# Performance work log

Measured on AMD Instinct MI355X. Metric: run time of the kernel, lower is better.

Reference implementation:

```python
"""One inference step of a hybrid autoregressive decoder (DEPTH layers) for two request groups sharing the same weights.

Per layer (pre-RMSNorm, plain residual adds):
  u = rmsnorm(x)
  x = x + W_o( sig(u Wg_a) * (NSA(u) W_oa) + sig(u Wg_b) * (DSA(u) W_ob) )   # parallel gated branches
  x = x + MemCrossAttn(rmsnorm(x), rmsnorm(mem))                            # 4 heads, 256 memory tokens
  x = x + ConvFFN(rmsnorm(x))                                                # causal depthwise conv width 3
final RMSNorm.
  NSA: 16 query heads (dim 64), 2 KV groups; branches: compressed blocks (len 32, stride 16, MLP summaries),
       top-16 selected blocks of 64 tokens (gathered), sliding window 512 (banded); per-head sigmoid branch gates.
  DSA: 8 query heads (dim 128), one shared K/V head; indexer with 16 heads (dim 64);
       each query keeps min(256, L/4) keys by indexer score and attends over the gathered keys.
  Partial rotary (theta 500000) on the first quarter of each head dim (NSA select/window, DSA attention and indexer).

Inputs:
  x_prompt (BATCH, SEQ, D_MODEL), x_sample (DEC_BATCH, DEC_SEQ, D_MODEL), mem_prompt (BATCH, 256, D_MODEL)
  cache_nsa_kv (DEPTH, POOL, PAGE_SIZE, 4, 2, 64)  paged rows [k_cmp, v_cmp, k_slc, v_slc]
  state_nsa_win (DEPTH, DEC_BATCH, min(512, PAST_LEN), 2, 2, 64)  last window rows [k_win, v_win]
  cache_dsa_kv (DEPTH, POOL, PAGE_SIZE, 320)  paged rows [k (128) | v (128) | indexer key (64)]
  cache_mem_kv (DEPTH, DEC_BATCH, 256, 2, 4, 128)  memory keys/values
  state_conv (DEPTH, DEC_BATCH, 2, 2*D_FF)  last two up-projected rows of the ConvFFN
  page_table (DEC_BATCH, PAST_LEN // PAGE_SIZE) int32, followed by the weights.
Returns the tuple:
  (y_prompt (BATCH, SEQ, D_MODEL), y_sample (DEC_BATCH, DEC_SEQ, D_MODEL),
   nsa_kv_prompt (DEPTH, BATCH, SEQ, 4, 2, 64), nsa_kv_sample (DEPTH, DEC_BATCH, DEC_SEQ, 4, 2, 64),
   nsa_win_prompt (DEPTH, BATCH, min(512, SEQ), 2, 2, 64), nsa_win_sample (DEPTH, DEC_BATCH, min(512, PAST_LEN), 2, 2, 64),
   dsa_kv_prompt (DEPTH, BATCH, SEQ, 320), dsa_kv_sample (DEPTH, DEC_BATCH, DEC_SEQ, 320),
   mem_kv_prompt (DEPTH, BATCH, 256, 2, 4, 128),
   conv_prompt (DEPTH, BATCH, 2, 2*D_FF), conv_sample (DEPTH, DEC_BATCH, 2, 2*D_FF))
"""
import jax
import jax.numpy as jnp
from jax import lax

D_MODEL = 2048
BATCH = 2
SEQ = 4096
DEPTH = 1
DEC_BATCH = 32
DEC_SEQ = 4
PAST_LEN = 8192
PAGE_SIZE = 128

N_HEADS_A = 16
HEAD_DIM_A = 64
KV_GROUPS_A = 2
CMP_BLOCK = 32
CMP_STRIDE = 16
CMP_HIDDEN = 256
SLC_BLOCK = 64
N_SELECT = 16
WINDOW = 512
N_HEADS_B = 8
HEAD_DIM_B = 128
IDX_HEADS = 16
IDX_DIM = 64
DSA_TOPK = 256
MEM_TOKENS = 256
MEM_HEADS = 4
MEM_HEAD_DIM = 128
D_FF = 5632
CONV_WIDTH = 3
ROPE_THETA = 500000.0
ROT_FRACTION = 4
Q_BLOCK = 128
EPS = 1e-6

KV_A = KV_GROUPS_A * HEAD_DIM_A
CMP_PER_SLC = SLC_BLOCK // CMP_STRIDE
DSA_ROW = 2 * HEAD_DIM_B + IDX_DIM
IN_SIZES = (N_HEADS_A * HEAD_DIM_A, 6 * KV_A, 3 * N_HEADS_A, N_HEADS_B * HEAD_DIM_B, 2 * HEAD_DIM_B,
            IDX_HEADS * IDX_DIM, IDX_DIM, IDX_HEADS, 2 * D_MODEL)
IN_OFFSETS = tuple(sum(IN_SIZES[:i + 1]) for i in range(len(IN_SIZES) - 1))
D_IN = sum(IN_SIZES)


def rmsnorm(x, g):
    xf = x.astype(jnp.float32)
    y = xf * lax.rsqrt(jnp.mean(xf * xf, axis=-1, keepdims=True) + EPS)
    return (y * g.astype(jnp.float32)).astype(x.dtype)


def rope_partial(x, pos):
    d = x.shape[-1]
    rot = d // ROT_FRACTION
    half = rot // 2
    inv = ROPE_THETA ** (-jnp.arange(half, dtype=jnp.float32) / half)
    ang = pos.astype(jnp.float32)[:, None] * inv[None, :]
    ang = ang.reshape((ang.shape[0],) + (1,) * (x.ndim - 3) + (half,))
    cos = jnp.cos(ang).astype(x.dtype)
    sin = jnp.sin(ang).astype(x.dtype)
    x1 = x[..., :half]
    x2 = x[..., half:rot]
    return jnp.concatenate([x1 * cos - x2 * sin, x2 * cos + x1 * sin, x[..., rot:]], axis=-1)


def masked_softmax(s, mask):
    s = jnp.where(mask, s, -jnp.inf)
    m = jnp.max(s, axis=-1, keepdims=True)
    m = jnp.where(jnp.isfinite(m), m, 0.0)
    e = jnp.exp(s - m)
    return e / jnp.maximum(jnp.sum(e, axis=-1, keepdims=True), 1e-30)


def pad_rows(a, n):
    return jnp.pad(a, [(0, 0), (0, n - a.shape[1])] + [(0, 0)] * (a.ndim - 2))


def gather_pages(pool, page_table):
    pages = pool[page_table]
    return pages.reshape((pages.shape[0], pages.shape[1] * pages.shape[2]) + pages.shape[3:])


def compress(raw, pe, w1, b1, w2):
    b, n, g, d = raw.shape
    nc = -(-n // CMP_STRIDE)
    ratio = CMP_BLOCK // CMP_STRIDE
    chunks = pad_rows(raw, (nc + ratio - 1) * CMP_STRIDE).reshape(b, nc + ratio - 1, CMP_STRIDE, g, d)
    blocks = jnp.concatenate([chunks[:, j:j + nc] for j in range(ratio)], axis=2) + pe[:, None, :]
    flat = jnp.swapaxes(blocks, 2, 3).reshape(b, nc, g, CMP_BLOCK * d)
    return jax.nn.gelu(flat @ w1 + b1) @ w2


def project(xn, w_in, pos):
    b, t, _ = xn.shape
    qa, kva, ga, qb, kvb, qi, ki, wi, gm = jnp.split(xn @ w_in, IN_OFFSETS, axis=-1)
    qa = qa.reshape(b, t, N_HEADS_A, HEAD_DIM_A)
    kva = kva.reshape(b, t, 6, KV_GROUPS_A, HEAD_DIM_A)
    kvb = kvb.reshape(b, t, 2, HEAD_DIM_B)
    gm = jax.nn.sigmoid(gm.reshape(b, t, 2, D_MODEL))
    return {
        'q_cmp': qa, 'q_rot': rope_partial(qa, pos),
        'k_cmp': kva[:, :, 0], 'v_cmp': kva[:, :, 1],
        'k_slc': rope_partial(kva[:, :, 2], pos), 'v_slc': kva[:, :, 3],
        'k_win': rope_partial(kva[:, :, 4], pos), 'v_win': kva[:, :, 5],
        'g_nsa': jax.nn.sigmoid(ga.reshape(b, t, 3, N_HEADS_A)),
        'q_b': rope_partial(qb.reshape(b, t, N_HEADS_B, HEAD_DIM_B), pos),
        'k_b': rope_partial(kvb[:, :, 0], pos), 'v_b': kvb[:, :, 1],
        'q_idx': rope_partial(qi.reshape(b, t, IDX_HEADS, IDX_DIM), pos),
        'k_idx': rope_partial(ki, pos), 'w_idx': wi,
        'g_a': gm[:, :, 0], 'g_b': gm[:, :, 1],
    }


def nsa_global(q_c, q_r, qpos, kc, vc, ks, vs):
    b, t, h, d = q_c.shape
    g = kc.shape[2]
    hpg = h // g
    nc = kc.shape[1]
    scale = d ** -0.5
    s = jnp.einsum('btghd,bngd->btghn', q_c.reshape(b, t, g, hpg, d), kc).astype(jnp.float32) * scale
    blk_last = jnp.arange(nc, dtype=jnp.int32) * CMP_STRIDE + (CMP_BLOCK - 1)
    p = masked_softmax(s, (blk_last[None, :] <= qpos[:, None])[None, :, None, None, :])
    o_cmp = jnp.einsum('btghn,bngd->btghd', p.astype(vc.dtype), vc)
    ns = ks.shape[1] // SLC_BLOCK
    imp = jnp.pad(p.sum(axis=3), ((0, 0), (0, 0), (0, 0), (0, ns * CMP_PER_SLC - nc)))
    imp = imp.reshape(b, t, g, ns, CMP_PER_SLC)
    score = imp.sum(-1) + jnp.pad(imp[..., -1], ((0, 0), (0, 0), (0, 0), (1, 0)))[..., :ns]
    blk = jnp.arange(ns, dtype=jnp.int32)[None, :]
    cur = (qpos // SLC_BLOCK)[:, None]
    visible = blk * SLC_BLOCK <= qpos[:, None]
    forced = (blk == 0) | (blk == cur) | (blk == cur - 1)
    score = jnp.where(forced[None, :, None, :], jnp.inf, jnp.where(visible[None, :, None, :], score, -jnp.inf))
    _, sel = lax.top_k(score, min(N_SELECT, ns))
    tok = (sel[..., None] * SLC_BLOCK + jnp.arange(SLC_BLOCK, dtype=jnp.int32)).reshape(b, t, g, -1)
    bi = jnp.arange(b)[:, None, None, None]
    gi = jnp.arange(g)[None, None, :, None]
    kg = ks[bi, tok, gi]
    vg = vs[bi, tok, gi]
    s2 = jnp.einsum('btghd,btgmd->btghm', q_r.reshape(b, t, g, hpg, d), kg).astype(jnp.float32) * scale
    p2 = masked_softmax(s2, (tok <= qpos[None, :, None, None])[:, :, :, None, :])
    o_slc = jnp.einsum('btghm,btgmd->btghd', p2.astype(vg.dtype), vg)
    return o_cmp.reshape(b, t, h, d), o_slc.reshape(b, t, h, d)


def window_attend(q, k, v, qpos, kpos):
    b, t, h, d = q.shape
    g = k.shape[2]
    s = jnp.einsum('btghd,bkgd->btghk', q.reshape(b, t, g, h // g, d), k).astype(jnp.float32) * d ** -0.5
    dist = qpos[:, None] - kpos[None, :]
    mask = (dist >= 0) & (dist < WINDOW) & (kpos >= 0)[None, :]
    p = masked_softmax(s, mask[None, :, None, None, :])
    return jnp.einsum('btghk,bkgd->btghd', p.astype(v.dtype), v).reshape(b, t, h, d)


def dsa_attend(q, q_idx, w_idx, qpos, k, v, k_idx, n_keep):
    b, t, h, d = q.shape
    n = k.shape[1]
    dots = jnp.einsum('bthd,bsd->bths', q_idx, k_idx).astype(jnp.float32) * IDX_DIM ** -0.5
    score = jnp.einsum('bth,bths->bts', w_idx.astype(jnp.float32) * IDX_HEADS ** -0.5, jax.nn.relu(dots))
    vis = jnp.arange(n, dtype=jnp.int32)[None, :] <= qpos[:, None]
    _, idx = lax.top_k(jnp.where(vis[None], score, -jnp.inf), n_keep)
    bi = jnp.arange(b)[:, None, None]
    kg = k[bi, idx]
    vg = v[bi, idx]
    s = jnp.einsum('bthd,btkd->bthk', q, kg).astype(jnp.float32) * d ** -0.5
    p = masked_softmax(s, (idx <= qpos[None, :, None])[:, :, None, :])
    return jnp.einsum('bthk,btkd->bthd', p.astype(vg.dtype), vg)


def nsa_combine(g, o_cmp, o_slc, o_win):
    return g[:, :, 0, :, None] * o_cmp + g[:, :, 1, :, None] * o_slc + g[:, :, 2, :, None] * o_win


def merge_branches(o_nsa, o_dsa, g_a, g_b, w_oa, w_ob, w_o):
    b, t = o_nsa.shape[:2]
    ya = o_nsa.reshape(b, t, -1) @ w_oa
    yb = o_dsa.reshape(b, t, -1) @ w_ob
    return (g_a * ya + g_b * yb) @ w_o


def mixer_prompt(xn, w_in, cmp_pe, cmp_w1, cmp_b1, cmp_w2, w_oa, w_ob, w_o):
    b, s, _ = xn.shape
    pos = jnp.arange(s, dtype=jnp.int32)
    p = project(xn, w_in, pos)
    kc = compress(p['k_cmp'], cmp_pe[0], cmp_w1[0], cmp_b1[0], cmp_w2[0])
    vc = compress(p['v_cmp'], cmp_pe[1], cmp_w1[1], cmp_b1[1], cmp_w2[1])
    n_rows = -(-s // SLC_BLOCK) * SLC_BLOCK
    ks = pad_rows(p['k_slc'], n_rows)
    vs = pad_rows(p['v_slc'], n_rows)
    nb = s // Q_BLOCK
    nback = -(-WINDOW // Q_BLOCK)

    def band(a):
        ap = jnp.pad(a, [(0, 0), (nback * Q_BLOCK, 0)] + [(0, 0)] * (a.ndim - 2))
        ap = ap.reshape((b, nb + nback, Q_BLOCK) + a.shape[2:])
        return jnp.moveaxis(jnp.concatenate([ap[:, j:j + nb] for j in range(nback + 1)], axis=2), 1, 0)

    kpos_p = jnp.arange(-nback * Q_BLOCK, s, dtype=jnp.int32).reshape(nb + nback, Q_BLOCK)
    kpos_band = jnp.concatenate([kpos_p[j:j + nb] for j in range(nback + 1)], axis=1)
    n_keep = min(DSA_TOPK, s // 4)

    def blocks(a):
        return jnp.moveaxis(a.reshape((b, nb, Q_BLOCK) + a.shape[2:]), 1, 0)

    def block_fn(xs):
        qc, qr, g, qb, qi, wi, kw, vw, qpos, kpos = xs
        o_cmp, o_slc = nsa_global(qc, qr, qpos, kc, vc, ks, vs)
        o_win = window_attend(qr, kw, vw, qpos, kpos)
        o_dsa = dsa_attend(qb, qi, wi, qpos, p['k_b'], p['v_b'], p['k_idx'], n_keep)
        return nsa_combine(g, o_cmp, o_slc, o_win), o_dsa

    xs = (blocks(p['q_cmp']), blocks(p['q_rot']), blocks(p['g_nsa']), blocks(p['q_b']), blocks(p['q_idx']),
          blocks(p['w_idx']), band(p['k_win']), band(p['v_win']), pos.reshape(nb, Q_BLOCK), kpos_band)
    o_nsa, o_dsa = lax.map(block_fn, xs)

    def unblock(a):
        return jnp.moveaxis(a, 0, 1).reshape((b, s) + a.shape[3:])

    y = merge_branches(unblock(o_nsa), unblock(o_dsa), p['g_a'], p['g_b'], w_oa, w_ob, w_o)
    nsa_rows = jnp.stack([p['k_cmp'], p['v_cmp'], p['k_slc'], p['v_slc']], axis=2)
    win_state = jnp.stack([p['k_win'], p['v_win']], axis=2)[:, -min(WINDOW, s):]
    dsa_rows = jnp.concatenate([p['k_b'], p['v_b'], p['k_idx']], axis=-1)
    return y, nsa_rows, win_state, dsa_rows


def mixer_sample(xn, cache_nsa, win_buf, cache_dsa, page_table, w_in, cmp_pe, cmp_w1, cmp_b1, cmp_w2,
                 w_oa, w_ob, w_o):
    b, t, _ = xn.shape
    pos = PAST_LEN + jnp.arange(t, dtype=jnp.int32)
    p = project(xn, w_in, pos)
    nsa_rows = jnp.stack([p['k_cmp'], p['v_cmp'], p['k_slc'], p['v_slc']], axis=2)
    full = jnp.concatenate([gather_pages(cache_nsa, page_table), nsa_rows], axis=1)
    n_keys = full.shape[1]
    kc = compress(full[:, :, 0], cmp_pe[0], cmp_w1[0], cmp_b1[0], cmp_w2[0])
    vc = compress(full[:, :, 1], cmp_pe[1], cmp_w1[1], cmp_b1[1], cmp_w2[1])
    n_rows = -(-n_keys // SLC_BLOCK) * SLC_BLOCK
    o_cmp, o_slc = nsa_global(p['q_cmp'], p['q_rot'], pos, kc, vc,
                              pad_rows(full[:, :, 2], n_rows), pad_rows(full[:, :, 3], n_rows))
    w_len = win_buf.shape[1]
    win_all = jnp.concatenate([win_buf, jnp.stack([p['k_win'], p['v_win']], axis=2)], axis=1)
    kpos = jnp.concatenate([PAST_LEN - w_len + jnp.arange(w_len, dtype=jnp.int32), pos])
    o_win = window_attend(p['q_rot'], win_all[:, :, 0], win_all[:, :, 1], pos, kpos)
    dsa_rows = jnp.concatenate([p['k_b'], p['v_b'], p['k_idx']], axis=-1)
    dfull = jnp.concatenate([gather_pages(cache_dsa, page_table), dsa_rows], axis=1)
    o_dsa = dsa_attend(p['q_b'], p['q_idx'], p['w_idx'], pos, dfull[..., :HEAD_DIM_B],
                       dfull[..., HEAD_DIM_B:2 * HEAD_DIM_B], dfull[..., 2 * HEAD_DIM_B:], min(DSA_TOPK, n_keys // 4))
    y = merge_branches(nsa_combine(p['g_nsa'], o_cmp, o_slc, o_win), o_dsa, p['g_a'], p['g_b'], w_oa, w_ob, w_o)
    return y, nsa_rows, win_all[:, -w_len:], dsa_rows


def mem_kv(mem, g, w_kv):
    b, m, _ = mem.shape
    return (rmsnorm(mem, g) @ w_kv).reshape(b, m, 2, MEM_HEADS, MEM_HEAD_DIM)


def mem_attend(hn, kv, w_q, w_o):
    b, t, _ = hn.shape
    q = (hn @ w_q).reshape(b, t, MEM_HEADS, MEM_HEAD_DIM)
    s = jnp.einsum('bthd,bmhd->bthm', q, kv[:, :, 0]).astype(jnp.float32) * MEM_HEAD_DIM ** -0.5
    p = jax.nn.softmax(s, axis=-1).astype(kv.dtype)
    o = jnp.einsum('bthm,bmhd->bthd', p, kv[:, :, 1])
    return o.reshape(b, t, -1) @ w_o


def conv_ffn(hn, prev, w_up, conv_w, conv_b, w_down):
    t = hn.shape[1]
    ext = jnp.concatenate([prev, hn @ w_up], axis=1)
    c = conv_b + sum(ext[:, j:j + t] * conv_w[j] for j in range(CONV_WIDTH))
    gate, up = jnp.split(c, 2, axis=-1)
    return (jax.nn.silu(gate) * up) @ w_down, ext[:, t:]


def setup_inputs(seed: int = 0) -> dict:
    key = jax.random.key(seed)
    ks = jax.random.split(key, 27)
    n_pages = PAST_LEN // PAGE_SIZE
    used = DEC_BATCH * n_pages
    pool = (5 * used + 3) // 4
    w_len = min(WINDOW, PAST_LEN)

    def nrm(k, shape, scale=1.0):
        return jax.random.normal(k, shape, jnp.float32) * scale

    return {
        'x_prompt': nrm(ks[0], (BATCH, SEQ, D_MODEL)),
        'x_sample': nrm(ks[1], (DEC_BATCH, DEC_SEQ, D_MODEL)),
        'mem_prompt': nrm(ks[2], (BATCH, MEM_TOKENS, D_MODEL)),
        'cache_nsa_kv': nrm(ks[3], (DEPTH, pool, PAGE_SIZE, 4, KV_GROUPS_A, HEAD_DIM_A)),
        'state_nsa_win': nrm(ks[4], (DEPTH, DEC_BATCH, w_len, 2, KV_GROUPS_A, HEAD_DIM_A)),
        'cache_dsa_kv': nrm(ks[5], (DEPTH, pool, PAGE_SIZE, DSA_ROW)),
        'cache_mem_kv': nrm(ks[6], (DEPTH, DEC_BATCH, MEM_TOKENS, 2, MEM_HEADS, MEM_HEAD_DIM)),
        'state_conv': nrm(ks[7], (DEPTH, DEC_BATCH, CONV_WIDTH - 1, 2 * D_FF)),
        'page_table': jax.random.permutation(ks[8], pool)[:used].reshape(DEC_BATCH, n_pages).astype(jnp.int32),
        'norm_g': 1.0 + nrm(ks[9], (DEPTH, 4, D_MODEL), 0.02),
        'w_in': nrm(ks[10], (DEPTH, D_MODEL, D_IN), D_MODEL ** -0.5),
        'cmp_pe': nrm(ks[11], (DEPTH, 2, CMP_BLOCK, HEAD_DIM_A), 0.1),
        'cmp_w1': nrm(ks[12], (DEPTH, 2, CMP_BLOCK * HEAD_DIM_A, CMP_HIDDEN), (CMP_BLOCK * HEAD_DIM_A) ** -0.5),
        'cmp_b1': nrm(ks[13], (DEPTH, 2, CMP_HIDDEN), 0.01),
        'cmp_w2': nrm(ks[14], (DEPTH, 2, CMP_HIDDEN, HEAD_DIM_A), CMP_HIDDEN ** -0.5),
        'w_out_a': nrm(ks[15], (DEPTH, N_HEADS_A * HEAD_DIM_A, D_MODEL), (N_HEADS_A * HEAD_DIM_A) ** -0.5),
        'w_out_b': nrm(ks[16], (DEPTH, N_HEADS_B * HEAD_DIM_B, D_MODEL), (N_HEADS_B * HEAD_DIM_B) ** -0.5),
        'w_out': nrm(ks[17], (DEPTH, D_MODEL, D_MODEL), D_MODEL ** -0.5),
        'w_mem_q': nrm(ks[18], (DEPTH, D_MODEL, MEM_HEADS * MEM_HEAD_DIM), D_MODEL ** -0.5),
        'w_mem_kv': nrm(ks[19], (DEPTH, D_MODEL, 2 * MEM_HEADS * MEM_HEAD_DIM), D_MODEL ** -0.5),
        'w_mem_out': nrm(ks[20], (DEPTH, MEM_HEADS * MEM_HEAD_DIM, D_MODEL), (MEM_HEADS * MEM_HEAD_DIM) ** -0.5),
        'w_up': nrm(ks[21], (DEPTH, D_MODEL, 2 * D_FF), D_MODEL ** -0.5),
        'conv_w': nrm(ks[22], (DEPTH, CONV_WIDTH, 2 * D_FF), CONV_WIDTH ** -0.5),
        'conv_b': nrm(ks[23], (DEPTH, 2 * D_FF), 0.01),
        'w_down': nrm(ks[24], (DEPTH, D_FF, D_MODEL), D_FF ** -0.5),
        'final_g': 1.0 + nrm(ks[25], (D_MODEL,), 0.02),
    }


def reference(x_prompt, x_sample, mem_prompt, cache_nsa_kv, state_nsa_win, cache_dsa_kv, cache_mem_kv, state_conv,
              page_table, norm_g, w_in, cmp_pe, cmp_w1, cmp_b1, cmp_w2, w_out_a, w_out_b, w_out, w_mem_q, w_mem_kv,
              w_mem_out, w_up, conv_w, conv_b, w_down, final_g):
    xp, xs = x_prompt, x_sample
    nsa_p, nsa_s, win_p, win_s, dsa_p, dsa_s, mem_p, conv_p, conv_s = [], [], [], [], [], [], [], [], []
    for l in range(DEPTH):
        yp, a, bwin, c = mixer_prompt(rmsnorm(xp, norm_g[l, 0]), w_in[l], cmp_pe[l], cmp_w1[l], cmp_b1[l], cmp_w2[l],
                                      w_out_a[l], w_out_b[l], w_out[l])
        nsa_p.append(a); win_p.append(bwin); dsa_p.append(c)
        ys, a, bwin, c = mixer_sample(rmsnorm(xs, norm_g[l, 0]), cache_nsa_kv[l], state_nsa_win[l], cache_dsa_kv[l],
                                      page_table, w_in[l], cmp_pe[l], cmp_w1[l], cmp_b1[l], cmp_w2[l],
                                      w_out_a[l], w_out_b[l], w_out[l])
        nsa_s.append(a); win_s.append(bwin); dsa_s.append(c)
        xp = xp + yp
        xs = xs + ys
        kv_p = mem_kv(mem_prompt, norm_g[l, 2], w_mem_kv[l])
        mem_p.append(kv_p)
        xp = xp + mem_attend(rmsnorm(xp, norm_g[l, 1]), kv_p, w_mem_q[l], w_mem_out[l])
        xs = xs + mem_attend(rmsnorm(xs, norm_g[l, 1]), cache_mem_kv[l], w_mem_q[l], w_mem_out[l])
        fp, cp = conv_ffn(rmsnorm(xp, norm_g[l, 3]), jnp.zeros((xp.shape[0], CONV_WIDTH - 1, 2 * D_FF), xp.dtype),
                          w_up[l], conv_w[l], conv_b[l], w_down[l])
        fs, cs = conv_ffn(rmsnorm(xs, norm_g[l, 3]), state_conv[l], w_up[l], conv_w[l], conv_b[l], w_down[l])
        conv_p.append(cp); conv_s.append(cs)
        xp = xp + fp
        xs = xs + fs
    y_prompt = rmsnorm(xp, final_g)
    y_sample = rmsnorm(xs, final_g)
    return (y_prompt, y_sample, jnp.stack(nsa_p), jnp.stack(nsa_s), jnp.stack(win_p), jnp.stack(win_s),
            jnp.stack(dsa_p), jnp.stack(dsa_s), jnp.stack(mem_p), jnp.stack(conv_p), jnp.stack(conv_s))
```

## Files before the change

### kernel.hip

```cpp
#include <hip/hip_runtime.h>
#include <cstdio>
#include <cstdint>

#define DI __device__ __forceinline__
#define LAS __attribute__((address_space(3)))
typedef unsigned short bf16_t;
typedef short bf16x8 __attribute__((ext_vector_type(8)));
typedef float f32x4 __attribute__((ext_vector_type(4)));
typedef float f32x2 __attribute__((ext_vector_type(2)));
typedef unsigned u32x4 __attribute__((ext_vector_type(4)));
typedef unsigned u32x2 __attribute__((ext_vector_type(2)));

constexpr int DM = 2048, SEQ = 4096, TP = 8192, TS = 128, TT = 8320, MP = 8448;
constexpr int DIN = 8320, DINP = 8448, DFF = 5632, DFF2 = 11264;
constexpr int NPAGES = 64;
constexpr int C_QA = 0, C_KVA = 1024, C_GA = 1792, C_QB = 1840, C_KVB = 2864, C_QI = 3120, C_KI = 4144, C_WI = 4208, C_GM = 4224;
constexpr size_t O_YP = 0, O_YS = O_YP + (size_t)TP * DM, O_NSAP = O_YS + (size_t)TS * DM, O_NSAS = O_NSAP + (size_t)TP * 512, O_WINP = O_NSAS + (size_t)TS * 512,
                 O_WINS = O_WINP + (size_t)2 * 512 * 256, O_DSAP = O_WINS + (size_t)32 * 512 * 256, O_DSAS = O_DSAP + (size_t)TP * 320, O_MEMP = O_DSAS + (size_t)TS * 320,
                 O_CONVP = O_MEMP + (size_t)512 * 1024, O_CONVS = O_CONVP + (size_t)2 * 2 * DFF2, O_END = O_CONVS + (size_t)32 * 2 * DFF2;
static_assert(O_END == 29708288, "output size");
enum { I_XP = 0, I_XS, I_MEM, I_CNSA, I_SWIN, I_CDSA, I_CMEM, I_SCONV, I_PT, I_NG, I_WIN, I_PE, I_CW1, I_CB1, I_CW2, I_WOA, I_WOB, I_WO, I_WMQ, I_WMKV, I_WMO, I_WUP, I_CVW, I_CVB, I_WDN, I_FG, N_IN };

constexpr size_t al256(size_t x) { return (x + 255) & ~(size_t)255; }
constexpr size_t WS_CTL = 0, CTL_BYTES = 1u << 20;
constexpr size_t WS_BT_IN = CTL_BYTES;
constexpr size_t WS_BT_OA = WS_BT_IN + (size_t)DINP * DM * 2;
constexpr size_t WS_BT_OB = WS_BT_OA + (size_t)DM * 1024 * 2;
constexpr size_t WS_BT_O = WS_BT_OB + (size_t)DM * 1024 * 2;
constexpr size_t WS_BT_MQ = WS_BT_O + (size_t)DM * DM * 2;
constexpr size_t WS_BT_MKV = WS_BT_MQ + (size_t)512 * DM * 2;
constexpr size_t WS_BT_MO = WS_BT_MKV + (size_t)1024 * DM * 2;
constexpr size_t WS_BT_UP = WS_BT_MO + (size_t)DM * 512 * 2;
constexpr size_t WS_BT_DN = WS_BT_UP + (size_t)DFF2 * DM * 2;
constexpr size_t WS_BT_C1 = WS_BT_DN + (size_t)DM * DFF * 2;
constexpr size_t WS_XN = WS_BT_C1 + (size_t)2 * 256 * 2048 * 2;
constexpr size_t WS_MEMN = WS_XN + (size_t)MP * DM * 2;
constexpr size_t WS_P = WS_MEMN + (size_t)512 * DM * 2;
constexpr size_t WS_QC = WS_P + (size_t)MP * DINP * 4;
constexpr size_t WS_QR = WS_QC + (size_t)MP * 1024 * 2;
constexpr size_t WS_QB = WS_QR + (size_t)MP * 1024 * 2;
constexpr size_t WS_QI = WS_QB + (size_t)MP * 1024 * 2;
constexpr size_t WS_GN = WS_QI + (size_t)MP * 1024 * 2;
constexpr size_t WS_WI = WS_GN + (size_t)MP * 48 * 4;
constexpr size_t WS_GAB = WS_WI + (size_t)MP * 16 * 4;
constexpr size_t WS_KW = WS_GAB + (size_t)MP * 4096 * 2;
constexpr int KCP_ROWS = SEQ + 32;
constexpr size_t WS_KCRAW = WS_KW + (size_t)MP * 256 * 4;
constexpr size_t KCS_OFF = (size_t)8 * KCP_ROWS * 64;
constexpr size_t WS_BPART = al256(WS_KCRAW + (KCS_OFF + (size_t)128 * 8192 * 64 + 64 * 64) * 2);
constexpr size_t WS_BIASC = WS_BPART + 16 * 512 * 4;
constexpr int HC_ROWS = 132 * 256;
constexpr size_t WS_HC = WS_BIASC + 512 * 4;
constexpr size_t WS_KCV = WS_HC + (size_t)2 * HC_ROWS * 256 * 2;
constexpr size_t WS_OCMP = WS_KCV + (size_t)34 * 4 * 512 * 64 * 4;
constexpr size_t WS_SEL = WS_OCMP + (size_t)MP * 1024 * 4;
constexpr size_t WS_IDX = WS_SEL + (size_t)MP * 32 * 4;
constexpr size_t WS_ONSA = WS_IDX + (size_t)MP * 256 * 4;
constexpr size_t WS_ODSA = WS_ONSA + (size_t)MP * 1024 * 2;
constexpr size_t WS_TMPG = WS_ODSA + (size_t)MP * 1024 * 2;
constexpr size_t WS_MG = WS_TMPG + (size_t)MP * DM * 4;
constexpr size_t WS_X1 = WS_MG + (size_t)MP * DM * 2;
constexpr size_t WS_X2 = WS_X1 + (size_t)MP * DM * 4;
constexpr size_t WS_X3 = WS_X2 + (size_t)MP * DM * 4;
constexpr size_t WS_QMB = WS_X3 + (size_t)MP * DM * 4;
constexpr size_t WS_OM = WS_QMB + (size_t)MP * 512 * 2;
constexpr size_t WS_UB = WS_OM + (size_t)MP * 512 * 2;
constexpr size_t WS_ACT = WS_UB + (size_t)MP * DFF2 * 2;
constexpr size_t WS_NSAF = WS_ACT + (size_t)MP * DFF * 2;
constexpr size_t WS_KCF = WS_NSAF + (size_t)4 * 128 * 8192 * 2;
constexpr size_t WS_KIF = WS_KCF + (size_t)34 * 2 * 16 * 4096 * 2;
constexpr size_t WS_DSAB = WS_KIF + (size_t)2 * 256 * 1024 * 2;
constexpr size_t WS_PART = WS_DSAB + (size_t)2 * 4096 * 256 * 2;
constexpr size_t WS_KIFS = WS_PART + (size_t)22 * 128 * DM * 4;
constexpr size_t WS_END = WS_KIFS + (size_t)32 * 513 * 1024 * 2;
static_assert(WS_END < (size_t)2400 * 1024 * 1024, "ws map too large");
constexpr int CW_BAR = 4096;

constexpr int RING_BYTES = 131072, LDS_BYTES = 147456, MISC_OFF = LDS_BYTES - 256;

#define LDS_WAIT() asm volatile("s_waitcnt lgkmcnt(0)" ::: "memory")
#define VM_WAIT() asm volatile("s_waitcnt vmcnt(0)" ::: "memory")
DI unsigned cvt_pk_bf16(float lo, float hi) { unsigned r; asm volatile("v_cvt_pk_bf16_f32 %0, %1, %2" : "=v"(r) : "v"(lo), "v"(hi)); return r; }
DI float bf2f(bf16_t b) { return __uint_as_float(((unsigned)b) << 16); }
DI bf16x8 cvt8(f32x4 a, f32x4 b) { u32x4 w; w.x = cvt_pk_bf16(a.x, a.y); w.y = cvt_pk_bf16(a.z, a.w); w.z = cvt_pk_bf16(b.x, b.y); w.w = cvt_pk_bf16(b.z, b.w); return __builtin_bit_cast(bf16x8, w); }
DI u32x2 cvt4(f32x4 a) { u32x2 w; w.x = cvt_pk_bf16(a.x, a.y); w.y = cvt_pk_bf16(a.z, a.w); return w; }
DI float wave_sum(float v) {
#pragma unroll
    for (int o = 1; o < 64; o <<= 1) v += __shfl_xor(v, o);
    return v;
}
DI f32x4 shfl_xor4(f32x4 v, int m) { f32x4 r; r.x = __shfl_xor(v.x, m); r.y = __shfl_xor(v.y, m); r.z = __shfl_xor(v.z, m); r.w = __shfl_xor(v.w, m); return r; }
DI float sigmoidf_(float x) { return 1.f / (1.f + __expf(-x)); }
#define MFMA16(a, b, c) __builtin_amdgcn_mfma_f32_16x16x32_bf16((a), (b), (c), 0, 0, 0)
namespace pg8 {
constexpr int BM = 256, BK = 64, HALF = 128, HTB = HALF * BK * 2  , STAGE_BYTES = 8 * HTB, NXCD = 8, WGM = 8;
__host__ __device__ __forceinline__ int lds_byte(int r, int c) { const int st = (r >> 4) * 2 + (c >> 5), rr = r & 15, cc = c & 31, ob = rr * 64 + cc * 2; return st * 1024 + (ob ^ (((ob >> 9) & 1) << 5)); }
__host__ __device__ __forceinline__ void stage_rc(int b, int& R, int& C) { const int st = b / 1024, sb = b % 1024, swz = sb ^ (((sb >> 9) & 1) << 5); R = (st >> 1) * 16 + swz / 64; C = (st & 1) * 32 + (swz % 64) / 2; }

struct Unit { int pm, pn, ks; };
struct Gemm { const bf16_t* A; const bf16_t* Bt; int lda, ldb, K; };

struct StaticOrder {
    int nM, nN, nwg, G, c, lda, ldb;
    __device__ void init(int nM_, int nN_, int G_, int c_, int lda_, int ldb_) { nM = nM_; nN = nN_; nwg = nM * nN; G = G_; c = c_; lda = lda_; ldb = ldb_; }
    __device__ bool next(int i, Unit& u) const { return at((long)i * G + c, u); }
    __device__ bool at(long L, Unit& u) const {
        if (L >= nwg) return false;
        int wgid = (int)L; { const int q = nwg / NXCD, r = nwg % NXCD, xcd = wgid % NXCD, off = wgid / NXCD; wgid = (xcd < r ? xcd * (q + 1) : r * (q + 1) + (xcd - r) * q) + off; }
        const int nig = WGM * nN, gid = wgid / nig, fm = gid * WGM, gsz = (nM - fm) < WGM ? (nM - fm) : WGM;
        u.pm = fm + ((wgid % nig) % gsz); u.pn = (wgid % nig) / gsz; u.ks = 0; return true;
    }
    __device__ __forceinline__ size_t offA(const Unit& u) const { return (size_t)u.pm * BM * lda * 2; }
    __device__ __forceinline__ size_t offB(const Unit& u) const { return (size_t)u.pn * BM * ldb * 2; }
};

template <class F> struct EpiEach {
    static constexpr bool HAS_MID = false;
    F f;
    __device__ __forceinline__ void operator()(const f32x4 (&acc)[2][2][4][2], const Unit& u, int wr, int wc, int fr, int fq) const {
#pragma unroll
        for (int ai = 0; ai < 2; ++ai)
#pragma unroll
            for (int m = 0; m < 4; ++m) { const int row = ai * HALF + wr * 64 + m * 16 + fr;
#pragma unroll
                for (int bj = 0; bj < 2; ++bj)
#pragma unroll
                    for (int n = 0; n < 2; ++n) f(u, row, bj * HALF + wc * 32 + n * 16 + 4 * fq, acc[ai][bj][m][n]); }
    }
};

template <class Epi, class Sched>
__device__ __forceinline__ void gemm_phase(LAS unsigned char* lds, const Gemm g, const Sched& S, const Epi& E) {
    const int tid = threadIdx.x, wid = __builtin_amdgcn_readfirstlane(tid >> 6), lane = tid & 63, wr = wid >> 2, wc = wid & 3, fr = lane & 15, fq = lane >> 4;
    const int nt = g.K / BK;
    unsigned voffA[2], voffB[2];
#pragma unroll
    for (int i = 0; i < 2; ++i) { int R, C; stage_rc(tid * 16 + i * 8192, R, C); voffA[i] = (unsigned)(R * g.lda + C) * 2u; voffB[i] = (unsigned)(R * g.ldb + C) * 2u; }
    const size_t kstep = (size_t)(BK * 2);
    const size_t hA = (size_t)HALF * g.lda * 2, hB = (size_t)HALF * g.ldb * 2;
    const unsigned ldsw = (unsigned)wid * 1024u;
    const int aoff = lds_byte(wr * 64 + fr, fq * 8), boff = lds_byte(wc * 32 + fr, fq * 8);
#define PG8_SA(b, h) (((b) * 2 + (h)) * HTB)
#define PG8_SB(b, h) ((4 + (b) * 2 + (h)) * HTB)
#define PG8_STAGE(bufoff, gbase, voff) do { _Pragma("unroll") for (int _i = 0; _i < 2; ++_i) \
        __builtin_amdgcn_global_load_lds((const unsigned*)((const char*)(gbase) + (voff)[_i]), (LAS unsigned*)(lds + (bufoff) + ldsw + _i * 8192), 16, 0, 0); } while (0)
#define PG8_LDA(dst, b, h) do { _Pragma("unroll") for (int m = 0; m < 4; ++m) _Pragma("unroll") for (int k = 0; k < 2; ++k) dst[m][k] = *(const LAS bf16x8*)(lds + PG8_SA(b, h) + aoff + m * 2048 + k * 1024); } while (0)
#define PG8_LDB(dst, b, h) do { _Pragma("unroll") for (int n = 0; n < 2; ++n) _Pragma("unroll") for (int k = 0; k < 2; ++k) dst[n][k] = *(const LAS bf16x8*)(lds + PG8_SB(b, h) + boff + n * 2048 + k * 1024); } while (0)
#define PG8_MMA(ai, bj, At, Bt) do { __builtin_amdgcn_s_setprio(1); _Pragma("unroll") for (int m = 0; m < 4; ++m) _Pragma("unroll") for (int n = 0; n < 2; ++n) _Pragma("unroll") for (int k = 0; k < 2; ++k) \
        acc[ai][bj][m][n] = __builtin_amdgcn_mfma_f32_16x16x32_bf16(Bt[n][k], At[m][k], acc[ai][bj][m][n], 0, 0, 0); __builtin_amdgcn_s_setprio(0); } while (0)
#define PG8_WAIT_V(n) asm volatile("s_waitcnt vmcnt(" #n ")" ::: "memory")
#define PG8_WAIT_L(n) asm volatile("s_waitcnt lgkmcnt(" #n ")" ::: "memory")
#define PG8_BAR __builtin_amdgcn_s_barrier()
#define PG8_SCHED __builtin_amdgcn_sched_barrier(0)
    Unit cur, nxt; int ui = 0;
    if (!S.next(0, cur)) return;
    f32x4 acc[2][2][4][2];
#pragma unroll
    for (int a = 0; a < 2; ++a)
#pragma unroll
        for (int b = 0; b < 2; ++b)
#pragma unroll
            for (int m = 0; m < 4; ++m)
#pragma unroll
                for (int n = 0; n < 2; ++n) acc[a][b][m][n] = (f32x4){0.f, 0.f, 0.f, 0.f};
    bf16x8 At[4][2], B0[2][2], B1[2][2];
    const char* cA = (const char*)g.A + S.offA(cur); const char* cB = (const char*)g.Bt + S.offB(cur);
    PG8_STAGE(PG8_SB(0, 0), cB, voffB); PG8_STAGE(PG8_SB(0, 1), cB + hB, voffB); PG8_STAGE(PG8_SA(0, 0), cA, voffA); PG8_STAGE(PG8_SA(0, 1), cA + hA, voffA);
    if (wr == 1) PG8_BAR;
    PG8_WAIT_V(2); PG8_BAR;
    PG8_STAGE(PG8_SB(1, 0), cB + kstep, voffB); PG8_STAGE(PG8_SA(1, 0), cA + kstep, voffA); PG8_STAGE(PG8_SB(1, 1), cB + hB + kstep, voffB);
    PG8_WAIT_V(6); PG8_BAR;
    for (;;) {
        const bool has_next = S.next(ui + 1, nxt);
        const char* nA = has_next ? (const char*)g.A + S.offA(nxt) : cA; const char* nB = has_next ? (const char*)g.Bt + S.offB(nxt) : cB;
        constexpr int NHALF = Epi::HAS_MID ? 2 : 1; const int tlen = nt / NHALF;
#pragma unroll 1
        for (int hf = 0; hf < NHALF; ++hf) {
#pragma unroll 1
        for (int t = hf * tlen; t < (hf + 1) * tlen; t += 2) {
            const bool last = (t == nt - 2);
            const char* a1 = cA + (size_t)(t + 1) * kstep;
            const char* a2 = last ? nA : cA + (size_t)(t + 2) * kstep; const char* b2 = last ? nB : cB + (size_t)(t + 2) * kstep;
            const char* a3 = a2 + kstep; const char* b3 = b2 + kstep;
            PG8_LDB(B0, 0, 0); PG8_LDB(B1, 0, 1); PG8_SCHED; PG8_LDA(At, 0, 0); PG8_STAGE(PG8_SA(1, 1), a1 + hA, voffA);
            PG8_WAIT_V(8); PG8_WAIT_L(0); PG8_BAR; PG8_MMA(0, 0, At, B0); PG8_MMA(0, 1, At, B1); PG8_BAR; PG8_SCHED;
            PG8_LDA(At, 0, 1); PG8_STAGE(PG8_SB(0, 0), b2, voffB); PG8_STAGE(PG8_SB(0, 1), b2 + hB, voffB); PG8_STAGE(PG8_SA(0, 0), a2, voffA);
            PG8_WAIT_V(8); PG8_WAIT_L(0); PG8_BAR; PG8_MMA(1, 0, At, B0); PG8_MMA(1, 1, At, B1); PG8_BAR; PG8_SCHED;
            PG8_LDB(B0, 1, 0); PG8_LDB(B1, 1, 1); PG8_SCHED; PG8_LDA(At, 1, 0); PG8_STAGE(PG8_SA(0, 1), a2 + hA, voffA);
            PG8_WAIT_V(8); PG8_WAIT_L(0); PG8_BAR; PG8_MMA(0, 0, At, B0); PG8_MMA(0, 1, At, B1); PG8_BAR; PG8_SCHED;
            PG8_LDA(At, 1, 1); PG8_STAGE(PG8_SB(1, 0), b3, voffB); PG8_STAGE(PG8_SB(1, 1), b3 + hB, voffB); PG8_STAGE(PG8_SA(1, 0), a3, voffA);
            PG8_WAIT_V(8); PG8_WAIT_L(0); PG8_BAR; PG8_MMA(1, 0, At, B0); PG8_MMA(1, 1, At, B1); PG8_BAR; PG8_SCHED;
        }
        if constexpr (Epi::HAS_MID) { if (hf == 0) E.mid(acc, cur, wr, wc, fr, fq); }
        }
        if (wr == 0) PG8_BAR;
        E(acc, cur, wr, wc, fr, fq);
        if (!has_next) break;
#pragma unroll
        for (int a = 0; a < 2; ++a)
#pragma unroll
            for (int b = 0; b < 2; ++b)
#pragma unroll
                for (int m = 0; m < 4; ++m)
#pragma unroll
                    for (int n = 0; n < 2; ++n) acc[a][b][m][n] = (f32x4){0.f, 0.f, 0.f, 0.f};
        cur = nxt; cA = nA; cB = nB; ++ui;
        if (wr == 1) PG8_BAR;
    }
    PG8_WAIT_V(0);
    PG8_BAR;
#undef PG8_SA
#undef PG8_SB
#undef PG8_STAGE
#undef PG8_LDA
#undef PG8_LDB
#undef PG8_MMA
#undef PG8_WAIT_V
#undef PG8_WAIT_L
#undef PG8_BAR
#undef PG8_SCHED
}
}
#define XB_TMO      128
#define XB_XCNT(j)  (256  + 64 * (j))
#define XB_XSUB(j)  (1280 + 64 * (j))
#define XB_XGEN(j)  (2304 + 64 * (j))
#define XB_TOP      3328
#define XB_TOPGEN   3392
#define XCD_BAR_WORDS 3456
#define XB_SPIN_CAP (1u << 18)

__device__ __forceinline__ unsigned xb_ld(unsigned* p)              { return __hip_atomic_load(p, __ATOMIC_RELAXED, __HIP_MEMORY_SCOPE_AGENT); }
__device__ __forceinline__ unsigned xb_add(unsigned* p, unsigned v) { return __hip_atomic_fetch_add(p, v, __ATOMIC_RELAXED, __HIP_MEMORY_SCOPE_AGENT); }
__device__ __forceinline__ unsigned xb_xcc_id() { return (unsigned)__builtin_amdgcn_s_getreg((3 << 11) | 20) & 0xFu; }
#define XB_SPIN(cond, bar) do { unsigned _sp = 0; while (cond) { __builtin_amdgcn_s_sleep(1); \
    if ((++_sp & 255u) == 0u) { if (xb_ld(&(bar)[XB_TMO])) break; if (_sp > XB_SPIN_CAP) { atomicAdd(&(bar)[XB_TMO], 1u); break; } } } } while (0)

struct XcdBarrier {
    unsigned* bar; unsigned x;
    volatile LAS unsigned* st;
};

__device__ __forceinline__ XcdBarrier xcd_barrier_post(unsigned* bar, volatile LAS unsigned* st) {
    XcdBarrier b; b.bar = bar; b.x = xb_xcc_id(); b.st = st;
    if (threadIdx.x == 0) (void)xb_add(&bar[XB_XCNT(b.x)], 1u);
    return b;
}
__device__ __forceinline__ void xcd_barrier_complete(unsigned* bar, unsigned x, unsigned& nloc, unsigned& nx) {
    const unsigned G = gridDim.x * gridDim.y * gridDim.z;
    unsigned sum, cnt, mine, sp = 0u;
    for (;;) {
        sum = 0u; cnt = 0u; mine = 0u;
#pragma unroll
        for (unsigned j = 0; j < 16; ++j) { const unsigned c = xb_ld(&bar[XB_XCNT(j)]); sum += c; cnt += (c > 0u) ? 1u : 0u; mine = (j == x) ? c : mine; }
        if (sum == G) break;
        __builtin_amdgcn_s_sleep(1);
        if ((++sp & 255u) == 0u) { if (xb_ld(&bar[XB_TMO])) break; if (sp > XB_SPIN_CAP) { atomicAdd(&bar[XB_TMO], 1u); break; } }
    }
    nloc = mine > 0u ? mine : 1u; nx = cnt > 0u ? cnt : 1u;
}

__device__ __forceinline__ void xcd_barrier(const XcdBarrier& b) {
    asm volatile("s_waitcnt vmcnt(0)" ::: "memory");
    __syncthreads();
    if (threadIdx.x == 0) {
        unsigned* bar = b.bar;
        __builtin_amdgcn_s_waitcnt(0);
        unsigned nloc = b.st[0], nx = b.st[1];
        if (nloc == 0u) { xcd_barrier_complete(bar, b.x, nloc, nx); b.st[0] = nloc; b.st[1] = nx; }
        const unsigned old = xb_add(&bar[XB_XSUB(b.x)], 1u);
        const unsigned gen = old / nloc;
        if (old + 1u == (gen + 1u) * nloc) {
            __builtin_amdgcn_fence(__ATOMIC_RELEASE, "agent");
            asm volatile("s_waitcnt vmcnt(0)" ::: "memory");
            const unsigned og = xb_add(&bar[XB_TOP], 1u);
            const unsigned tg = og / nx;
            if (og + 1u == (tg + 1u) * nx) xb_add(&bar[XB_TOPGEN], 1u);
            else XB_SPIN(xb_ld(&bar[XB_TOPGEN]) == tg, bar);
            __builtin_amdgcn_fence(__ATOMIC_ACQUIRE, "agent");
            xb_add(&bar[XB_XGEN(b.x)], 1u);
            asm volatile("s_waitcnt vmcnt(0)" ::: "memory");
        } else {
            XB_SPIN(xb_ld(&bar[XB_XGEN(b.x)]) == gen, bar);
            __builtin_amdgcn_fence(__ATOMIC_ACQUIRE, "agent");
            asm volatile("s_waitcnt vmcnt(0)" ::: "memory");
        }
    }
    __syncthreads();
}
struct Args { const void* in[N_IN]; float* out; unsigned char* ws; int ph_lo, ph_hi; };
constexpr int NWAVES = 8, NTHR = 512;

struct FStoreF32 { float* C; int ldc; DI void operator()(const pg8::Unit& u, int row, int col, f32x4 v) const { *(f32x4*)(C + (size_t)(u.pm * 256 + row) * ldc + u.pn * 256 + col) = v; } };

DI void p0_transpose_item(const float* W, int K, int N, bf16_t* WT, LAS float* scr, int item, int lane, int ldw = 0) {
    if (ldw == 0) ldw = K;
    const int nblk = N / 32, kb = item / nblk, nb = item % nblk, k0 = 64 * kb, n0 = 32 * nb;
#pragma unroll 8
    for (int i = 0; i < 32; ++i) { const int kk = 2 * i + (lane >> 5); scr[kk * 33 + (lane & 31)] = W[(size_t)(k0 + kk) * N + n0 + (lane & 31)]; }
    LDS_WAIT();
    const int c = lane & 7;
#pragma unroll
    for (int j = 0; j < 4; ++j) { const int n = (lane >> 3) + 8 * j; const LAS float* s = scr + (8 * c) * 33 + n;
        u32x4 o; o.x = cvt_pk_bf16(s[0 * 33], s[1 * 33]); o.y = cvt_pk_bf16(s[2 * 33], s[3 * 33]); o.z = cvt_pk_bf16(s[4 * 33], s[5 * 33]); o.w = cvt_pk_bf16(s[6 * 33], s[7 * 33]);
        *(u32x4*)(WT + (size_t)(n0 + n) * ldw + k0 + 8 * c) = o; }
    LDS_WAIT();
}
DI void rms_row_bf16(const float* xrow, const float* g, bf16_t* orow, int lane) {
    const f32x4* xr = (const f32x4*)xrow + lane; const f32x4* gr = (const f32x4*)g + lane;
    f32x4 v[8]; float s = 0.f;
#pragma unroll
    for (int j = 0; j < 8; ++j) { v[j] = xr[64 * j]; s += (v[j].x * v[j].x + v[j].y * v[j].y) + (v[j].z * v[j].z + v[j].w * v[j].w); }
    const float rstd = rsqrtf(wave_sum(s) * (1.f / 2048.f) + 1e-6f);
    u32x2* o8 = (u32x2*)orow + lane;
#pragma unroll
    for (int j = 0; j < 8; ++j) { const f32x4 gg = gr[64 * j]; o8[64 * j] = cvt4(v[j] * rstd * gg); }
}

constexpr int NT_IN = 32 * 260, NT_OA = 16 * 64, NT_O = 32 * 64, NT_MQ = 32 * 16, NT_MKV = 32 * 32, NT_MO = 8 * 64, NT_UP = 32 * 352, NT_DN = 88 * 64, NT_C1 = 32 * 8;
constexpr int N_PG = 32 * NPAGES, N_BP = 128, N_WC = 32 * 508;
constexpr int PI_A = NT_IN + NT_MKV + TT + 512;
constexpr int PI_B = PI_A + 2 * N_PG + 2 * NT_C1 + N_BP + N_WC;
constexpr int PI_C = PI_B + NT_UP + NT_DN + NT_O + 2 * NT_OA + NT_MQ + NT_MO;
DI void prologue_item(const Args& a, LAS float* scr, int lane, int it) {
    unsigned char* ws = a.ws; int r = it;
    if (r < NT_IN) { p0_transpose_item((const float*)a.in[I_WIN], DM, DIN, (bf16_t*)(ws + WS_BT_IN), scr, r, lane); return; } r -= NT_IN;
    if (r < NT_MKV) { p0_transpose_item((const float*)a.in[I_WMKV], DM, 1024, (bf16_t*)(ws + WS_BT_MKV), scr, r, lane); return; } r -= NT_MKV;
    if (r < TT) {
        const float* xrow = r < TP ? (const float*)a.in[I_XP] + (size_t)r * DM : (const float*)a.in[I_XS] + (size_t)(r - TP) * DM;
        rms_row_bf16(xrow, (const float*)a.in[I_NG], (bf16_t*)(ws + WS_XN) + (size_t)r * DM, lane); return; } r -= TT;
    if (r < 512) { rms_row_bf16((const float*)a.in[I_MEM] + (size_t)r * DM, (const float*)a.in[I_NG] + 2 * DM, (bf16_t*)(ws + WS_MEMN) + (size_t)r * DM, lane); return; } r -= 512;
    if (r < N_PG) {
        const int db = r >> 6, pj = r & 63; const int page = ((const int*)a.in[I_PT])[db * NPAGES + pj];
        const float* src = (const float*)a.in[I_CNSA] + (size_t)page * 128 * 512;
        bf16_t* dst = (bf16_t*)(ws + WS_KCRAW) + KCS_OFF;
        const int c = lane >> 5, g = (lane >> 4) & 1, d0 = (lane & 15) * 4;
        bf16_t* drow = dst + ((size_t)((db * 2 + c) * 2 + g) * 8192 + pj * 128) * 64 + d0;
#pragma unroll 8
        for (int s = 0; s < 128; ++s) { const f32x4 v = *(const f32x4*)(src + (size_t)s * 512 + lane * 4); *(u32x2*)(drow + (size_t)s * 64) = cvt4(v); }
        return; } r -= N_PG;
    if (r < N_PG) {
        const int db = r >> 6, pj = r & 63; const int page = ((const int*)a.in[I_PT])[db * NPAGES + pj];
        const float* src = (const float*)a.in[I_CDSA] + (size_t)page * 128 * 320 + 256;
        bf16_t* dst = (bf16_t*)(ws + WS_KIFS) + ((size_t)db * 513 + pj * 8) * 1024;
        const int sl = lane >> 4, d0 = (lane & 15) * 4;
#pragma unroll 8
        for (int i = 0; i < 32; ++i) { const int slot = 4 * i + sl; const f32x4 v = *(const f32x4*)(src + (size_t)slot * 320 + d0);
            *(u32x2*)(dst + ((size_t)(slot >> 4) * 2 + (d0 >> 5)) * 512 + (((d0 >> 3) & 3) * 16 + (slot & 15)) * 8 + ((d0 >> 2) & 1) * 4) = cvt4(v); }
        return; } r -= N_PG;
    if (r < NT_C1) { p0_transpose_item((const float*)a.in[I_CW1], 2048, 256, (bf16_t*)(ws + WS_BT_C1), scr, r, lane); return; } r -= NT_C1;
    if (r < NT_C1) { p0_transpose_item((const float*)a.in[I_CW1] + (size_t)2048 * 256, 2048, 256, (bf16_t*)(ws + WS_BT_C1) + (size_t)256 * 2048, scr, r, lane); return; } r -= NT_C1;
    if (r < N_BP) {
        const int kv = r >> 6, nch = (r >> 4) & 3, kch = r & 15, n = nch * 64 + lane;
        const float* pe = (const float*)a.in[I_PE] + (size_t)kv * 2048 + kch * 128; const float* w1 = (const float*)a.in[I_CW1] + ((size_t)kv * 2048 + kch * 128) * 256 + n;
        float acc = 0.f;
#pragma unroll 8
        for (int k = 0; k < 128; ++k) acc += pe[k] * w1[(size_t)k * 256];
        ((float*)(ws + WS_BPART))[(kch * 2 + kv) * 256 + n] = acc; return; } r -= N_BP;
    if (r < N_WC) {
        const int db = r / 508, j = r % 508;
        const f32x4 v = *((const f32x4*)((const float*)a.in[I_SWIN] + ((size_t)db * 512 + j + 4) * 256) + lane);
        *((f32x4*)(a.out + O_WINS + ((size_t)db * 512 + j) * 256) + lane) = v; return; } r -= N_WC;
    if (r < NT_UP) { p0_transpose_item((const float*)a.in[I_WUP], DM, DFF2, (bf16_t*)(ws + WS_BT_UP), scr, r, lane); return; } r -= NT_UP;
    if (r < NT_DN) { p0_transpose_item((const float*)a.in[I_WDN], DFF, DM, (bf16_t*)(ws + WS_BT_DN), scr, r, lane); return; } r -= NT_DN;
    if (r < NT_O) { p0_transpose_item((const float*)a.in[I_WO], DM, DM, (bf16_t*)(ws + WS_BT_O), scr, r, lane); return; } r -= NT_O;
    if (r < NT_OA) { p0_transpose_item((const float*)a.in[I_WOA], 1024, DM, (bf16_t*)(ws + WS_BT_OA), scr, r, lane, 2048); return; } r -= NT_OA;
    if (r < NT_OA) { p0_transpose_item((const float*)a.in[I_WOB], 1024, DM, (bf16_t*)(ws + WS_BT_OA) + 1024, scr, r, lane, 2048); return; } r -= NT_OA;
    if (r < NT_MQ) { p0_transpose_item((const float*)a.in[I_WMQ], DM, 512, (bf16_t*)(ws + WS_BT_MQ), scr, r, lane); return; } r -= NT_MQ;
    p0_transpose_item((const float*)a.in[I_WMO], 512, DM, (bf16_t*)(ws + WS_BT_MO), scr, r, lane);
}
DI void prologue_fill(const Args& a, LAS unsigned char* lds, unsigned* ctr, int lo, int hi) {
    const int tid = threadIdx.x, lane = tid & 63, wave = __builtin_amdgcn_readfirstlane(tid >> 6);
    LAS float* scr = (LAS float*)(lds + wave * 16384);
#pragma unroll 1
    for (;;) { int v = 0; if (lane == 0) v = (int)__hip_atomic_fetch_add(ctr, 1u, __ATOMIC_RELAXED, __HIP_MEMORY_SCOPE_AGENT); const int it = lo + __builtin_amdgcn_readfirstlane(v); if (it >= hi) break; prologue_item(a, scr, lane, it); }
}
DI void phase0(const Args& a, LAS unsigned char* lds) {
    const int tid = threadIdx.x, lane = tid & 63, wave = __builtin_amdgcn_readfirstlane(tid >> 6);
    const int gw = blockIdx.x * NWAVES + wave, NGW = gridDim.x * NWAVES;
    LAS float* scr = (LAS float*)(lds + wave * 16384);
    unsigned char* ws = a.ws;
#pragma unroll 1
    for (int it = gw; it < PI_C; it += NGW) prologue_item(a, scr, lane, it);
    { const size_t gt = (size_t)blockIdx.x * NTHR + tid, NG = (size_t)gridDim.x * NTHR; const u32x4 z = (u32x4){0u, 0u, 0u, 0u};
      u32x4* p1 = (u32x4*)((bf16_t*)(ws + WS_BT_IN) + (size_t)DIN * DM); u32x4* p2 = (u32x4*)((bf16_t*)(ws + WS_XN) + (size_t)TT * DM);
      for (size_t i = gt; i < (size_t)128 * DM / 8; i += NG) { p1[i] = z; p2[i] = z; } }
}

DI f32x4 rope4(f32x4 v, f32x4 pv, int d0, int half, int tb, float cv, float sv) {
    const int fi = tb + (d0 & (half - 1));
    f32x4 c, s;
    c.x = __shfl(cv, fi); c.y = __shfl(cv, fi + 1); c.z = __shfl(cv, fi + 2); c.w = __shfl(cv, fi + 3);
    s.x = __shfl(sv, fi); s.y = __shfl(sv, fi + 1); s.z = __shfl(sv, fi + 2); s.w = __shfl(sv, fi + 3);
    const f32x4 lo = v * c - pv * s, hi = v * c + pv * s;
    return d0 < half ? lo : (d0 < 2 * half ? hi : v);
}
DI f32x4 sig4(f32x4 v) { f32x4 r; r.x = sigmoidf_(v.x); r.y = sigmoidf_(v.y); r.z = sigmoidf_(v.z); r.w = sigmoidf_(v.w); return r; }

DI void phase2(const Args& a, LAS unsigned char* lds) {
    const int tid = threadIdx.x, lane = tid & 63, wave = __builtin_amdgcn_readfirstlane(tid >> 6);
    const int gw = blockIdx.x * NWAVES + wave, NGW = gridDim.x * NWAVES;
    unsigned char* ws = a.ws; float* out = a.out;
    const float* P = (const float*)(ws + WS_P);
    bf16_t* QC = (bf16_t*)(ws + WS_QC); bf16_t* QR = (bf16_t*)(ws + WS_QR); bf16_t* QB = (bf16_t*)(ws + WS_QB); bf16_t* QI = (bf16_t*)(ws + WS_QI);
    float* GN = (float*)(ws + WS_GN); float* WI = (float*)(ws + WS_WI); bf16_t* GAB = (bf16_t*)(ws + WS_GAB); float* KW = (float*)(ws + WS_KW);
    bf16_t* KCP = (bf16_t*)(ws + WS_KCRAW); bf16_t* NSAF = (bf16_t*)(ws + WS_NSAF);
    if (gw == 0) {
        for (int i = lane; i < 512; i += 64) { float s = ((const float*)a.in[I_CB1])[i];
            for (int k = 0; k < 16; ++k) s += ((const float*)(ws + WS_BPART))[k * 512 + i];
            ((float*)(ws + WS_BIASC))[i] = s; }
    }
    for (int r = gw; r < TT; r += NGW) {
        const bool pr = r < TP; const int b = r >> 12, s = r & 4095, q = r - TP, db = q >> 2, tt = q & 3;
        const int pos = pr ? s : 8192 + tt;
        float cv, sv; { const float e = lane < 8 ? -(float)lane / 8.f : -(float)((lane - 8) & 15) / 16.f; const float inv = powf(500000.f, e); const float ang = (float)pos * inv; cv = cosf(ang); sv = sinf(ang); }
        const float* Pr = P + (size_t)r * DINP;
        f32x4 L_qa[4], L_kva[3], L_qb[4], L_qi[4], L_gm[16];
#pragma unroll
        for (int i = 0; i < 4; ++i) { L_qa[i] = *(const f32x4*)(Pr + C_QA + 256 * i + 4 * lane); L_qb[i] = *(const f32x4*)(Pr + C_QB + 256 * i + 4 * lane); L_qi[i] = *(const f32x4*)(Pr + C_QI + 256 * i + 4 * lane); }
#pragma unroll
        for (int i = 0; i < 3; ++i) L_kva[i] = *(const f32x4*)(Pr + C_KVA + 256 * i + 4 * lane);
#pragma unroll
        for (int i = 0; i < 16; ++i) L_gm[i] = *(const f32x4*)(Pr + C_GM + 256 * i + 4 * lane);
        const f32x4 L_ga = lane < 12 ? *(const f32x4*)(Pr + C_GA + 4 * lane) : (f32x4){0.f, 0.f, 0.f, 0.f};
        const f32x4 L_kvb = *(const f32x4*)(Pr + C_KVB + 4 * lane);
        const f32x4 L_ki = lane < 16 ? *(const f32x4*)(Pr + C_KI + 4 * lane) : (f32x4){0.f, 0.f, 0.f, 0.f};
        const f32x4 L_wi = lane < 4 ? *(const f32x4*)(Pr + C_WI + 4 * lane) : (f32x4){0.f, 0.f, 0.f, 0.f};
#pragma unroll
        for (int i = 0; i < 4; ++i) { const int col = 256 * i + 4 * lane; const f32x4 v = L_qa[i]; const f32x4 pv = shfl_xor4(v, 2);
            const f32x4 rv = rope4(v, pv, (4 * lane) & 63, 8, 0, cv, sv);
            *(u32x2*)(QC + (size_t)r * 1024 + col) = cvt4(v); *(u32x2*)(QR + (size_t)r * 1024 + col) = cvt4(rv); }
#pragma unroll
        for (int i = 0; i < 3; ++i) { const int cl = 256 * i + 4 * lane; const f32x4 v = L_kva[i]; const f32x4 pv = shfl_xor4(v, 2);
            const int j = cl >> 7, g = (cl >> 6) & 1, d0 = cl & 63;
            const f32x4 rv = rope4(v, pv, d0, 8, 0, cv, sv); const f32x4 o = (j == 2 || j == 4) ? rv : v;
            if (pr && j >= 2) {
                bf16_t* tile = NSAF + ((size_t)((b * 2 + g) * 128 + (s >> 5)) * 4 + (j - 2)) * 2048; const int slot = s & 31;
                if ((j & 1) == 0) { *(u32x2*)(tile + (((d0 >> 5) * 2 + (slot >> 4)) * 64 + ((d0 >> 3) & 3) * 16 + (slot & 15)) * 8 + ((d0 >> 2) & 1) * 4) = cvt4(o); }
                else { const int kgv = (slot & 15) >> 2, jv = (slot & 3) + ((slot >> 4) << 2); const u32x2 w = cvt4(o);
                    bf16_t* t0 = tile + (((d0 >> 4) * 64 + kgv * 16 + (d0 & 15)) * 8) + jv;
                    t0[0] = (bf16_t)(w.x & 0xffffu); t0[8] = (bf16_t)(w.x >> 16); t0[16] = (bf16_t)(w.y & 0xffffu); t0[24] = (bf16_t)(w.y >> 16); }
            }
            if (j < 4) {
                float* dst = pr ? out + O_NSAP + ((size_t)r * 4 + j) * 128 + g * 64 + d0 : out + O_NSAS + ((size_t)q * 4 + j) * 128 + g * 64 + d0;
                *(f32x4*)dst = o;
                if (pr && j < 2) *(u32x2*)(KCP + ((size_t)((b * 2 + j) * 2 + g) * KCP_ROWS + s) * 64 + d0) = cvt4(o);
            } else {
                const int kv = j - 4;
                *(f32x4*)(KW + (size_t)r * 256 + kv * 128 + g * 64 + d0) = o;
                if (pr) { if (s >= SEQ - 512) *(f32x4*)(out + O_WINP + (((size_t)b * 512 + s - (SEQ - 512)) * 2 + kv) * 128 + g * 64 + d0) = o; }
                else *(f32x4*)(out + O_WINS + (((size_t)db * 512 + 508 + tt) * 2 + kv) * 128 + g * 64 + d0) = o;
            } }
        if (lane < 12) { const f32x4 v = L_ga; *(f32x4*)(GN + (size_t)r * 48 + 4 * lane) = sig4(v); }
#pragma unroll
        for (int i = 0; i < 4; ++i) { const int col = 256 * i + 4 * lane; const f32x4 v = L_qb[i]; const f32x4 pv = shfl_xor4(v, 4);
            const f32x4 rv = rope4(v, pv, (4 * lane) & 127, 16, 8, cv, sv);
            *(u32x2*)(QB + (size_t)r * 1024 + col) = cvt4(rv); }
        { const int cl = 4 * lane; const f32x4 v = L_kvb; const f32x4 pv = shfl_xor4(v, 4);
          const f32x4 rv = rope4(v, pv, cl & 127, 16, 8, cv, sv); const f32x4 o = cl < 128 ? rv : v;
          float* dst = pr ? out + O_DSAP + (size_t)r * 320 + cl : out + O_DSAS + (size_t)q * 320 + cl; *(f32x4*)dst = o;
          if (pr) *(u32x2*)((bf16_t*)(ws + WS_DSAB) + (size_t)r * 256 + cl) = cvt4(o); }
#pragma unroll
        for (int i = 0; i < 4; ++i) { const int col = 256 * i + 4 * lane; const f32x4 v = L_qi[i]; const f32x4 pv = shfl_xor4(v, 2);
            const f32x4 rv = rope4(v, pv, (4 * lane) & 63, 8, 0, cv, sv);
            *(u32x2*)(QI + (size_t)r * 1024 + col) = cvt4(rv); }
        { const f32x4 v = L_ki; const f32x4 pv = shfl_xor4(v, 2);
          const f32x4 rv = rope4(v, pv, (4 * lane) & 63, 8, 0, cv, sv);
          if (lane < 16) { float* dst = pr ? out + O_DSAP + (size_t)r * 320 + 256 + 4 * lane : out + O_DSAS + (size_t)q * 320 + 256 + 4 * lane; *(f32x4*)dst = rv;
              const int d0 = 4 * lane;
              if (pr) *(u32x2*)((bf16_t*)(ws + WS_KIF) + ((size_t)(b * 256 + (s >> 4)) * 2 + (d0 >> 5)) * 512 + (((d0 >> 3) & 3) * 16 + (s & 15)) * 8 + ((d0 >> 2) & 1) * 4) = cvt4(rv);
              else *(u32x2*)((bf16_t*)(ws + WS_KIFS) + ((size_t)(db * 513 + 512) * 2 + (d0 >> 5)) * 512 + (((d0 >> 3) & 3) * 16 + tt) * 8 + ((d0 >> 2) & 1) * 4) = cvt4(rv); }
          if (lane < 4) *(f32x4*)(WI + (size_t)r * 16 + 4 * lane) = L_wi; }
#pragma unroll
        for (int i = 0; i < 16; ++i) { const int col = 256 * i + 4 * lane; const f32x4 v = L_gm[i]; *(u32x2*)(GAB + (size_t)r * 4096 + col) = cvt4(sig4(v)); }
    }
}
struct P1Order { pg8::StaticOrder so;
    DI bool next(int i, pg8::Unit& u) const { const long L = (long)i * so.G + so.c; if (L < so.nwg) return so.at(L, u); const int j = (int)(L - so.nwg); if (j >= 8) return false; u.pm = j >> 2; u.pn = j & 3; u.ks = 1; return true; }
    DI size_t offA(const pg8::Unit& u) const { return (size_t)u.pm * 256 * DM * 2 + (u.ks ? (WS_MEMN - WS_XN) : 0); }
    DI size_t offB(const pg8::Unit& u) const { return (size_t)u.pn * 256 * DM * 2 + (u.ks ? (WS_BT_MKV - WS_BT_IN) : 0); }
};
struct FP1 { float* P; float* memkv; DI void operator()(const pg8::Unit& u, int row, int col, f32x4 v) const {
    if (u.ks) *(f32x4*)(memkv + (size_t)(u.pm * 256 + row) * 1024 + u.pn * 256 + col) = v; else *(f32x4*)(P + (size_t)(u.pm * 256 + row) * DINP + u.pn * 256 + col) = v; } };
DI void phase1(const Args& a, LAS unsigned char* lds) {
    unsigned char* ws = a.ws;
    pg8::Gemm g{(const bf16_t*)(ws + WS_XN), (const bf16_t*)(ws + WS_BT_IN), DM, DM, DM};
    P1Order S; S.so.init(MP / 256, DINP / 256, gridDim.x, blockIdx.x, DM, DM);
    pg8::EpiEach<FP1> E{FP1{(float*)(ws + WS_P), a.out + O_MEMP}};
    pg8::gemm_phase(lds, g, S, E);
}
struct CmpOrder { int G, c;
    DI bool next(int i, pg8::Unit& u) const { const int L = i * G + c; if (L >= 264) return false; u.pn = L / 132; u.pm = L % 132; u.ks = 0; return true; }
    DI size_t offA(const pg8::Unit& u) const { const int rt = u.pm, kv = u.pn; size_t e;
        if (rt < 4) { const int b = rt >> 1, g = rt & 1; e = (size_t)((b * 2 + kv) * 2 + g) * KCP_ROWS * 64; }
        else { const int s = rt - 4, db = s >> 2, g = (s >> 1) & 1, half = s & 1; e = KCS_OFF + ((size_t)((db * 2 + kv) * 2 + g) * 8192 + half * 4096) * 64; }
        return e * 2; }
    DI size_t offB(const pg8::Unit& u) const { return (size_t)u.pn * 256 * 2048 * 2; }
};
DI float gelu_tanh(float x) { const float u = 0.7978845608028654f * (x + 0.044715f * x * x * x); const float t = 1.f - 2.f / (1.f + __expf(2.f * u)); return 0.5f * x * (1.f + t); }
struct FCmpH { const float* biasc; bf16_t* HC;
    DI void operator()(const pg8::Unit& u, int row, int col, f32x4 v) const { const f32x4 bb = *(const f32x4*)(biasc + u.pn * 256 + col); f32x4 x = v + bb;
        x.x = gelu_tanh(x.x); x.y = gelu_tanh(x.y); x.z = gelu_tanh(x.z); x.w = gelu_tanh(x.w);
        *(u32x2*)(HC + ((size_t)(u.pn * 132 + u.pm) * 256 + row) * 256 + col) = cvt4(x); } };
DI void phase3(const Args& a, LAS unsigned char* lds) {
    unsigned char* ws = a.ws;
    pg8::Gemm g{(const bf16_t*)(ws + WS_KCRAW), (const bf16_t*)(ws + WS_BT_C1), 1024, 2048, 2048};
    CmpOrder S{(int)gridDim.x, (int)blockIdx.x};
    pg8::EpiEach<FCmpH> E{FCmpH{(const float*)(ws + WS_BIASC), (bf16_t*)(ws + WS_HC)}};
    pg8::gemm_phase(lds, g, S, E);
}
DI void phase4(const Args& a, LAS unsigned char* lds) {
    const int tid = threadIdx.x, lane = tid & 63, wave = __builtin_amdgcn_readfirstlane(tid >> 6);
    const int gw = blockIdx.x * NWAVES + wave, NGW = gridDim.x * NWAVES;
    unsigned char* ws = a.ws;
    LAS bf16_t* W2T = (LAS bf16_t*)lds;
    const float* w2 = (const float*)a.in[I_CW2];
    for (int idx = tid; idx < 2 * 256 * 64; idx += NTHR) { const int kv = idx >> 14, k = (idx >> 6) & 255, n = idx & 63; W2T[(kv * 64 + n) * 264 + k] = (bf16_t)(cvt_pk_bf16(w2[idx], 0.f) & 0xffffu); }
    __syncthreads();
    const bf16_t* HC = (const bf16_t*)(ws + WS_HC); bf16_t* KCF = (bf16_t*)(ws + WS_KCF);
    const int kg = lane >> 4, c16 = lane & 15;
    constexpr int NIT = 2 * HC_ROWS / 16;
    for (int it = gw; it < NIT; it += NGW) {
        const int kv = it / (HC_ROWS / 16), row0 = (it % (HC_ROWS / 16)) * 16;
        f32x4 acc[4];
#pragma unroll
        for (int nt = 0; nt < 4; ++nt) acc[nt] = (f32x4){0.f, 0.f, 0.f, 0.f};
#pragma unroll
        for (int ks = 0; ks < 8; ++ks) {
            const bf16x8 bfr = *(const bf16x8*)(HC + ((size_t)kv * HC_ROWS + row0 + c16) * 256 + 32 * ks + 8 * kg);
#pragma unroll
            for (int nt = 0; nt < 4; ++nt) { const bf16x8 afr = *(const LAS bf16x8*)(W2T + (kv * 64 + 16 * nt + c16) * 264 + 32 * ks + 8 * kg); acc[nt] = MFMA16(afr, bfr, acc[nt]); }
        }
        const int R = row0 + c16, rt = R >> 8, iin = R & 255; int seq, g, blk;
        if (rt < 4) { seq = rt >> 1; g = rt & 1; blk = iin; } else { const int s = rt - 4; seq = 2 + (s >> 2); g = (s >> 1) & 1; blk = (s & 1) * 256 + iin; }
        bf16_t* tile = KCF + ((size_t)(seq * 2 + g) * 16 + (blk >> 5)) * 4096; const int slot = blk & 31;
        if (kv == 0) {
#pragma unroll
            for (int nt = 0; nt < 4; ++nt) { const int d0 = 16 * nt + 4 * kg; *(u32x2*)(tile + (((d0 >> 5) * 2 + (slot >> 4)) * 64 + ((d0 >> 3) & 3) * 16 + (slot & 15)) * 8 + ((d0 >> 2) & 1) * 4) = cvt4(acc[nt]); }
        } else {
            const int kgv = (slot & 15) >> 2, jv = (slot & 3) + ((slot >> 4) << 2);
#pragma unroll
            for (int nt = 0; nt < 4; ++nt) { const u32x2 w = cvt4(acc[nt]); bf16_t* t0 = tile + 2048 + ((nt * 64 + kgv * 16 + 4 * kg) * 8) + jv;
                t0[0] = (bf16_t)(w.x & 0xffffu); t0[8] = (bf16_t)(w.x >> 16); t0[16] = (bf16_t)(w.y & 0xffffu); t0[24] = (bf16_t)(w.y >> 16); }
        }
    }
}

struct RowInfo { bool pr; int b, db, pos, seq; };
DI RowInfo rowinfo(int r) { RowInfo ri; ri.pr = r < TP; const int q = r - TP; ri.b = r >> 12; ri.db = q >> 2; ri.pos = ri.pr ? (r & 4095) : 8192 + (q & 3); ri.seq = ri.pr ? ri.b : 2 + ri.db; return ri; }
DI float xmax16(float x) { const auto r = __builtin_amdgcn_permlane16_swap(__float_as_uint(x), __float_as_uint(x), false, false); return fmaxf(__uint_as_float(r[0]), __uint_as_float(r[1])); }
DI float xmax32(float x) { const auto r = __builtin_amdgcn_permlane32_swap(__float_as_uint(x), __float_as_uint(x), false, false); return fmaxf(__uint_as_float(r[0]), __uint_as_float(r[1])); }
DI float xsum16(float x) { const auto r = __builtin_amdgcn_permlane16_swap(__float_as_uint(x), __float_as_uint(x), false, false); return __uint_as_float(r[0]) + __uint_as_float(r[1]); }
DI float xsum32(float x) { const auto r = __builtin_amdgcn_permlane32_swap(__float_as_uint(x), __float_as_uint(x), false, false); return __uint_as_float(r[0]) + __uint_as_float(r[1]); }
template <int CTRL> DI float dppf(float x) { return __int_as_float(__builtin_amdgcn_update_dpp(0, __float_as_int(x), CTRL, 0xF, 0xF, true)); }
DI float sum8(float x) { x += dppf<0xB1>(x); x += dppf<0x4E>(x); x += dppf<0x141>(x); return x; }
DI float sum16r(float x) { x = sum8(x); x += dppf<0x140>(x); return x; }
DI int q_next(unsigned* ctr, int lane) { int v = 0; if (lane == 0) v = (int)__hip_atomic_fetch_add(ctr, 1u, __ATOMIC_RELAXED, __HIP_MEMORY_SCOPE_AGENT); return __builtin_amdgcn_readfirstlane(v); }

template <int D> struct Flash { f32x4 o[D / 16]; float m, l; };
template <int D> DI void flash_init(Flash<D>& f) {
#pragma unroll
    for (int i = 0; i < D / 16; ++i) f.o[i] = (f32x4){0.f, 0.f, 0.f, 0.f};
    f.m = -INFINITY; f.l = 0.f; }
template <int D> DI float flash_linv(const Flash<D>& f) { return 1.f / fmaxf(xsum32(xsum16(f.l)), 1e-30f); }
DI bf16x8 ldk8(const float* p) { return cvt8(*(const f32x4*)p, *(const f32x4*)(p + 4)); }
DI int kslot(int kg, int j) { return j < 4 ? 4 * kg + j : 16 + 4 * kg + (j - 4); }
constexpr float LOG2E = 1.4426950408889634f;
DI float max8(const float (&v)[8]) { return fmaxf(fmaxf(fmaxf(v[0], v[1]), fmaxf(v[2], v[3])), fmaxf(fmaxf(v[4], v[5]), fmaxf(v[6], v[7]))); }
template <int D> DI void flash_rebase(Flash<D>& f, float mx) {
    mx = xmax32(xmax16(mx));
    const float mnew = fmaxf(f.m, mx), msafe = (mnew == -INFINITY) ? 0.f : mnew, alpha = __builtin_amdgcn_exp2f(f.m - msafe);
    f.l *= alpha; f.m = mnew;
#pragma unroll
    for (int dt = 0; dt < D / 16; ++dt) f.o[dt] *= alpha;
}
DI bf16x8 pack_p(const float (&p)[8]) { u32x4 w; w.x = cvt_pk_bf16(p[0], p[1]); w.y = cvt_pk_bf16(p[2], p[3]); w.z = cvt_pk_bf16(p[4], p[5]); w.w = cvt_pk_bf16(p[6], p[7]); return __builtin_bit_cast(bf16x8, w); }
template <int D> DI bf16x8 flash_update(Flash<D>& f, const float (&t)[8]) {
    const float mx = max8(t);
    if (!__all(mx <= f.m + 11.5f)) flash_rebase<D>(f, mx);
    const float mref = (f.m == -INFINITY) ? 0.f : f.m;
    float p[8], sum = 0.f;
#pragma unroll
    for (int e = 0; e < 8; ++e) { p[e] = __builtin_amdgcn_exp2f(t[e] - mref); sum += p[e]; }
    f.l += sum;
    return pack_p(p);
}
template <int D> DI bf16x8 flash_update_full(Flash<D>& f, const f32x4& s0, const f32x4& s1, float c) {
    const float r[8] = {s0[0], s0[1], s0[2], s0[3], s1[0], s1[1], s1[2], s1[3]};
    const float mx = max8(r) * c;
    if (!__all(mx <= f.m + 11.5f)) flash_rebase<D>(f, mx);
    const float nm = -f.m;
    float p[8], sum = 0.f;
#pragma unroll
    for (int e = 0; e < 8; ++e) { p[e] = __builtin_amdgcn_exp2f(fmaf(r[e], c, nm)); sum += p[e]; }
    f.l += sum;
    return pack_p(p);
}
template <int D> DI void flash_step(Flash<D>& f, const bf16x8 (&qf)[D / 32], const float* kp0, const float* kp1, const float* const (&vp)[8], unsigned okm, float c, int lane) {
    const int kg = lane >> 4, c16 = lane & 15;
    f32x4 s0 = (f32x4){0.f, 0.f, 0.f, 0.f}, s1 = s0;
#pragma unroll
    for (int ks = 0; ks < D / 32; ++ks) { const bf16x8 a0 = ldk8(kp0 + 32 * ks + 8 * kg), a1 = ldk8(kp1 + 32 * ks + 8 * kg); s0 = MFMA16(a0, qf[ks], s0); s1 = MFMA16(a1, qf[ks], s1); }
    float v[8];
#pragma unroll
    for (int j = 0; j < 4; ++j) { v[j] = ((okm >> j) & 1u) ? s0[j] * c : -INFINITY; v[4 + j] = ((okm >> (4 + j)) & 1u) ? s1[j] * c : -INFINITY; }
    const bf16x8 pb = flash_update<D>(f, v);
#pragma unroll
    for (int dt = 0; dt < D / 16; ++dt) {
        float x[8];
#pragma unroll
        for (int j = 0; j < 8; ++j) x[j] = vp[j][16 * dt + c16];
        u32x4 aw; aw.x = cvt_pk_bf16(x[0], x[1]); aw.y = cvt_pk_bf16(x[2], x[3]); aw.z = cvt_pk_bf16(x[4], x[5]); aw.w = cvt_pk_bf16(x[6], x[7]);
        f.o[dt] = MFMA16(__builtin_bit_cast(bf16x8, aw), pb, f.o[dt]);
    }
}
struct Tile64 { bf16x8 k[4]; bf16x8 v[4]; };
DI void load_tile64(Tile64& t, const bf16_t* kt, const bf16_t* vt, int lane) {
#pragma unroll
    for (int i = 0; i < 4; ++i) t.k[i] = *(const bf16x8*)(kt + (i * 64 + lane) * 8);
#pragma unroll
    for (int i = 0; i < 4; ++i) t.v[i] = *(const bf16x8*)(vt + (i * 64 + lane) * 8);
}
DI void flash_tile64(Flash<64>& f, const bf16x8 (&qf)[2], const Tile64& t, bool full, unsigned okm, float c) {
    f32x4 s0 = (f32x4){0.f, 0.f, 0.f, 0.f}, s1 = s0;
#pragma unroll
    for (int ks = 0; ks < 2; ++ks) { s0 = MFMA16(t.k[ks * 2], qf[ks], s0); s1 = MFMA16(t.k[ks * 2 + 1], qf[ks], s1); }
    bf16x8 pb;
    if (full) pb = flash_update_full<64>(f, s0, s1, c);
    else { float v[8];
#pragma unroll
        for (int j = 0; j < 4; ++j) { v[j] = ((okm >> j) & 1u) ? s0[j] * c : -INFINITY; v[4 + j] = ((okm >> (4 + j)) & 1u) ? s1[j] * c : -INFINITY; }
        pb = flash_update<64>(f, v); }
#pragma unroll
    for (int dt = 0; dt < 4; ++dt) f.o[dt] = MFMA16(t.v[dt], pb, f.o[dt]);
}

template <int OFF> DI void tr_read4(unsigned alo, unsigned ahi, u32x2 (&l)[4], u32x2 (&h)[4]) {
    asm volatile("ds_read_b64_tr_b16 %0, %8 offset:%10\n\tds_read_b64_tr_b16 %1, %9 offset:%10\n\tds_read_b64_tr_b16 %2, %8 offset:%11\n\tds_read_b64_tr_b16 %3, %9 offset:%11\n\t"
                 "ds_read_b64_tr_b16 %4, %8 offset:%12\n\tds_read_b64_tr_b16 %5, %9 offset:%12\n\tds_read_b64_tr_b16 %6, %8 offset:%13\n\tds_read_b64_tr_b16 %7, %9 offset:%13\n\ts_waitcnt lgkmcnt(0)"
                 : "=&v"(l[0]), "=&v"(h[0]), "=&v"(l[1]), "=&v"(h[1]), "=&v"(l[2]), "=&v"(h[2]), "=&v"(l[3]), "=&v"(h[3])
                 : "v"(alo), "v"(ahi), "i"(OFF), "i"(OFF + 32), "i"(OFF + 64), "i"(OFF + 96) : "memory");
}
template <int D> DI void lds_step(Flash<D>& f, const bf16x8 (&qf)[D / 32], LAS unsigned char* wl, unsigned okm, float c, int lane) {
    constexpr int P = 4 * D + 16;
    const int kg = lane >> 4, c16 = lane & 15;
    f32x4 s0 = (f32x4){0.f, 0.f, 0.f, 0.f}, s1 = s0;
#pragma unroll
    for (int ks = 0; ks < D / 32; ++ks) { const bf16x8 a0 = *(const LAS bf16x8*)(wl + c16 * P + (32 * ks + 8 * kg) * 2), a1 = *(const LAS bf16x8*)(wl + (16 + c16) * P + (32 * ks + 8 * kg) * 2);
        s0 = MFMA16(a0, qf[ks], s0); s1 = MFMA16(a1, qf[ks], s1); }
    float v[8];
#pragma unroll
    for (int j = 0; j < 4; ++j) { v[j] = ((okm >> j) & 1u) ? s0[j] * c : -INFINITY; v[4 + j] = ((okm >> (4 + j)) & 1u) ? s1[j] * c : -INFINITY; }
    const bf16x8 pb = flash_update<D>(f, v);
    const unsigned alo = (unsigned)(__SIZE_TYPE__)wl + (unsigned)((4 * kg + (c16 >> 2)) * P + 2 * D + 8 * (c16 & 3)), ahi = alo + 16u * P;
    { u32x2 vl[4], vh[4]; tr_read4<0>(alo, ahi, vl, vh);
#pragma unroll
      for (int dt = 0; dt < 4; ++dt) { u32x4 aw; aw.x = vl[dt].x; aw.y = vl[dt].y; aw.z = vh[dt].x; aw.w = vh[dt].y; f.o[dt] = MFMA16(__builtin_bit_cast(bf16x8, aw), pb, f.o[dt]); } }
    if constexpr (D == 128) { u32x2 vl[4], vh[4]; tr_read4<128>(alo, ahi, vl, vh);
#pragma unroll
      for (int dt = 0; dt < 4; ++dt) { u32x4 aw; aw.x = vl[dt].x; aw.y = vl[dt].y; aw.z = vh[dt].x; aw.w = vh[dt].y; f.o[4 + dt] = MFMA16(__builtin_bit_cast(bf16x8, aw), pb, f.o[4 + dt]); } }
}
DI void st128(LAS unsigned char* wl, const f32x4 (&rg)[32], int lane) {
#pragma unroll
    for (int i = 0; i < 32; ++i) *(LAS u32x2*)(wl + i * 528 + (lane >> 5) * 256 + (lane & 31) * 8) = cvt4(rg[i]);
}
DI void st64(LAS unsigned char* wl, const f32x4 (&rg)[16], int lane) {
#pragma unroll
    for (int j = 0; j < 16; ++j) *(LAS u32x2*)(wl + (2 * j + (lane >> 5)) * 272 + ((lane >> 4) & 1) * 128 + (lane & 15) * 8) = cvt4(rg[j]);
}

DI void cmp_item(const Args& a, LAS unsigned char* wl, int seq, int r0, int pos0, int g, int lane) {
    unsigned char* ws = a.ws;
    LAS float* imp = (LAS float*)wl; LAS float* scv = imp + 1040;
    const int kg = lane >> 4, c16 = lane & 15, tl = c16 >> 3, hh = c16 & 7;
    const int myrow = r0 + tl, qpos = pos0 + tl, head = g * 8 + hh;
    const bf16_t* QC = (const bf16_t*)(ws + WS_QC);
    bf16x8 qf[2];
#pragma unroll
    for (int ks = 0; ks < 2; ++ks) qf[ks] = *(const bf16x8*)(QC + (size_t)myrow * 1024 + head * 64 + 32 * ks + 8 * kg);
    const bf16_t* tb = (const bf16_t*)(ws + WS_KCF) + (size_t)(seq * 2 + g) * 16 * 4096;
    const int qlast = pos0 + 1, NV = qlast >= 31 ? ((qlast - 31) >> 4) + 1 : 0, nsteps = (NV + 31) >> 5;
    for (int i = lane; i < 1040; i += 64) imp[i] = 0.f;
    float m = -INFINITY, l = 0.f;
    { bf16x8 kc[4], kn[4];
#pragma unroll
      for (int i = 0; i < 4; ++i) { kc[i] = *(const bf16x8*)(tb + (i * 64 + lane) * 8); kn[i] = kc[i]; }
      for (int st = 0; st < nsteps; ++st) {
          if (st + 1 < nsteps) {
#pragma unroll
              for (int i = 0; i < 4; ++i) kn[i] = *(const bf16x8*)(tb + (size_t)(st + 1) * 4096 + (i * 64 + lane) * 8); }
          f32x4 s0 = (f32x4){0.f, 0.f, 0.f, 0.f}, s1 = s0;
#pragma unroll
          for (int ks = 0; ks < 2; ++ks) { s0 = MFMA16(kc[ks * 2], qf[ks], s0); s1 = MFMA16(kc[ks * 2 + 1], qf[ks], s1); }
          float v[8];
#pragma unroll
          for (int j = 0; j < 4; ++j) { const int n = 32 * st + 4 * kg + j; v[j] = (16 * n + 31 <= qpos) ? s0[j] * 0.125f : -INFINITY; v[4 + j] = (16 * (n + 16) + 31 <= qpos) ? s1[j] * 0.125f : -INFINITY; }
          float mx = fmaxf(fmaxf(fmaxf(v[0], v[1]), fmaxf(v[2], v[3])), fmaxf(fmaxf(v[4], v[5]), fmaxf(v[6], v[7])));
          if (!__all(mx <= m + 8.f)) { mx = xmax32(xmax16(mx)); const float mnew = fmaxf(m, mx), msafe = (mnew == -INFINITY) ? 0.f : mnew; l *= __expf(m - msafe); m = mnew; }
          const float mref = (m == -INFINITY) ? 0.f : m;
#pragma unroll
          for (int e = 0; e < 8; ++e) l += __expf(v[e] - mref);
#pragma unroll
          for (int i = 0; i < 4; ++i) kc[i] = kn[i];
      } }
    const float msafe = (m == -INFINITY) ? 0.f : m, linv = 1.f / fmaxf(xsum32(xsum16(l)), 1e-30f);
    f32x4 o[4];
#pragma unroll
    for (int dt = 0; dt < 4; ++dt) o[dt] = (f32x4){0.f, 0.f, 0.f, 0.f};
    { Tile64 tc, tn;
      if (nsteps) load_tile64(tc, tb, tb + 2048, lane);
      for (int st = 0; st < nsteps; ++st) {
          if (st + 1 < nsteps) load_tile64(tn, tb + (size_t)(st + 1) * 4096, tb + (size_t)(st + 1) * 4096 + 2048, lane);
          f32x4 s0 = (f32x4){0.f, 0.f, 0.f, 0.f}, s1 = s0;
#pragma unroll
          for (int ks = 0; ks < 2; ++ks) { s0 = MFMA16(tc.k[ks * 2], qf[ks], s0); s1 = MFMA16(tc.k[ks * 2 + 1], qf[ks], s1); }
          float p[8];
#pragma unroll
          for (int j = 0; j < 4; ++j) { const int n = 32 * st + 4 * kg + j;
              p[j] = (16 * n + 31 <= qpos) ? __expf(s0[j] * 0.125f - msafe) * linv : 0.f; p[4 + j] = (16 * (n + 16) + 31 <= qpos) ? __expf(s1[j] * 0.125f - msafe) * linv : 0.f; }
#pragma unroll
          for (int e = 0; e < 8; ++e) { const float t = sum8(p[e]); if (hh == 0) imp[tl * 520 + 32 * st + kslot(kg, e)] = t; }
          const bf16x8 pb = pack_p(p);
#pragma unroll
          for (int dt = 0; dt < 4; ++dt) o[dt] = MFMA16(tc.v[dt], pb, o[dt]);
          if (st + 1 < nsteps) tc = tn;
      } }
    float* OC = (float*)(ws + WS_OCMP) + (size_t)myrow * 1024 + head * 64 + 4 * kg;
#pragma unroll
    for (int dt = 0; dt < 4; ++dt) *(f32x4*)(OC + 16 * dt) = o[dt];
    LDS_WAIT();
    int* SEL = (int*)(ws + WS_SEL);
    for (int t2 = 0; t2 < 2; ++t2) {
        const int qp = pos0 + t2, cur = qp >> 6, nsb = cur + 1;
        int* selp = SEL + ((size_t)(r0 + t2) * 2 + g) * 16;
        if (nsb <= 16) { if (lane < 16) selp[lane] = lane < nsb ? lane : -1; }
        else {
            const LAS float* im = imp + t2 * 520;
            for (int j = lane; j < nsb; j += 64) { const float sc = (im[4 * j] + im[4 * j + 1]) + (im[4 * j + 2] + im[4 * j + 3]) + (j ? im[4 * j - 1] : 0.f);
                scv[j] = (j == 0 || j == cur || j == cur - 1) ? INFINITY : sc; }
            LDS_WAIT();
            for (int j = lane; j < nsb; j += 64) { const float vj = scv[j]; int rank = 0;
                for (int k = 0; k < nsb; ++k) { const float vk = scv[k]; rank += (vk > vj || (vk == vj && k < j)) ? 1 : 0; }
                if (rank < 16) selp[rank] = j; }
            LDS_WAIT();
        }
    }
}

DI const float* dsa_ptr(const Args& a, const RowInfo& ri, int idx) {
    if (ri.pr) return a.out + O_DSAP + ((size_t)ri.b * 4096 + idx) * 320;
    if (idx < 8192) return (const float*)a.in[I_CDSA] + ((size_t)((const int*)a.in[I_PT])[ri.db * NPAGES + (idx >> 7)] * 128 + (idx & 127)) * 320;
    return a.out + O_DSAS + ((size_t)ri.db * 4 + idx - 8192) * 320;
}
DI unsigned sortable(float x) { const unsigned u = __float_as_uint(x); return (u & 0x80000000u) ? ~u : (u | 0x80000000u); }
DI void idx_item_block(const Args& a, LAS unsigned char* lds, int r) {
    const int tid = threadIdx.x, lane = tid & 63, wave = __builtin_amdgcn_readfirstlane(tid >> 6);
    unsigned char* ws = a.ws;
    LAS unsigned* sc = (LAS unsigned*)lds; LAS unsigned* hist = sc + 8200; LAS unsigned* misc = hist + 256; LAS unsigned* wc = misc + 16;
    const RowInfo ri = rowinfo(r); const int n = ri.pos + 1;
    int* idxp = (int*)(ws + WS_IDX) + (size_t)r * 256;
    const int kg = lane >> 4, c16 = lane & 15;
    { const bf16_t* QI = (const bf16_t*)(ws + WS_QI); bf16x8 qa[2];
#pragma unroll
      for (int ks = 0; ks < 2; ++ks) qa[ks] = *(const bf16x8*)(QI + (size_t)r * 1024 + c16 * 64 + 32 * ks + 8 * kg);
      const f32x4 w4 = *(const f32x4*)((const float*)(ws + WS_WI) + (size_t)r * 16 + 4 * kg) * 0.03125f;
      const bf16_t* kb = (const bf16_t*)(ws + WS_KIFS) + (size_t)ri.db * 513 * 1024 + lane * 8;
      const int ntile = (n + 15) >> 4;
      constexpr int GT = 8;
      for (int T0 = wave; T0 < ntile; T0 += NWAVES * GT) {
          bf16x8 gk[GT][2];
#pragma unroll
          for (int i = 0; i < GT; ++i) { const int Tn = min(T0 + NWAVES * i, ntile - 1); gk[i][0] = *(const bf16x8*)(kb + (size_t)Tn * 1024); gk[i][1] = *(const bf16x8*)(kb + (size_t)Tn * 1024 + 512); }
#pragma unroll
          for (int i = 0; i < GT; ++i) { const int T = T0 + NWAVES * i; if (T < ntile) {
              f32x4 d = (f32x4){0.f, 0.f, 0.f, 0.f}; d = MFMA16(qa[0], gk[i][0], d); d = MFMA16(qa[1], gk[i][1], d);
              float x = (fmaxf(d[0], 0.f) * w4[0] + fmaxf(d[1], 0.f) * w4[1]) + (fmaxf(d[2], 0.f) * w4[2] + fmaxf(d[3], 0.f) * w4[3]);
              x = xsum32(xsum16(x)); const int key = 16 * T + c16; if (kg == 0 && key < n) sc[key] = sortable(x); } }
      } }
    __syncthreads();
    unsigned prefix = 0u, mask = 0u; int need = 256;
    for (int pass = 0; pass < 4; ++pass) { const int shift = 24 - 8 * pass;
        if (tid < 256) hist[tid] = 0u;
        __syncthreads();
        for (int i = tid; i < n; i += NTHR) { const unsigned u = sc[i]; if ((u & mask) == prefix) __hip_atomic_fetch_add(&hist[(u >> shift) & 255u], 1u, __ATOMIC_RELAXED, __HIP_MEMORY_SCOPE_WORKGROUP); }
        __syncthreads();
        if (wave == 0) { const int h0 = hist[4 * lane], h1 = hist[4 * lane + 1], h2 = hist[4 * lane + 2], h3 = hist[4 * lane + 3]; const int ls = h0 + h1 + h2 + h3; int suf = ls;
#pragma unroll
            for (int o = 1; o < 64; o <<= 1) { const int t = __shfl_down(suf, o); if (lane + o < 64) suf += t; }
            int above = suf - ls;
            if (above < need && need <= above + h3) { misc[0] = 4 * lane + 3; misc[1] = need - above; } above += h3;
            if (above < need && need <= above + h2) { misc[0] = 4 * lane + 2; misc[1] = need - above; } above += h2;
            if (above < need && need <= above + h1) { misc[0] = 4 * lane + 1; misc[1] = need - above; } above += h1;
            if (above < need && need <= above + h0) { misc[0] = 4 * lane + 0; misc[1] = need - above; } }
        __syncthreads();
        const unsigned bin = misc[0]; need = (int)misc[1]; prefix |= bin << shift; mask |= 0xFFu << shift;
    }
    const unsigned thr = prefix; const int need_eq = need; int run_gt = 0, run_eq = 0;
    for (int base = 0; base < n; base += NTHR) {
        const int i = base + tid; const unsigned u = i < n ? sc[i] : 0u; const bool gt = i < n && u > thr, eq = i < n && u == thr;
        const unsigned long long bg = __ballot(gt), be = __ballot(eq);
        if (lane == 0) { wc[wave * 2] = (unsigned)__popcll(bg); wc[wave * 2 + 1] = (unsigned)__popcll(be); }
        __syncthreads();
        int pg = 0, pe = 0, tg = 0, te = 0;
#pragma unroll
        for (int w = 0; w < NWAVES; ++w) { const int cg = (int)wc[2 * w], ce = (int)wc[2 * w + 1]; if (w < wave) { pg += cg; pe += ce; } tg += cg; te += ce; }
        const unsigned long long lm = (1ull << lane) - 1ull;
        const int gb = run_gt + pg + __popcll(bg & lm), eb = run_eq + pe + __popcll(be & lm);
        const int opos = gb + min(eb, need_eq);
        if ((gt || (eq && eb < need_eq)) && opos < 256) idxp[opos] = i;
        run_gt += tg; run_eq += te;
        __syncthreads();
    }
}
DI void idx_item_wave(const Args& a, LAS unsigned char* wl, int r, int lane) {
    unsigned char* ws = a.ws;
    LAS unsigned* sc = (LAS unsigned*)wl; LAS unsigned* hist = sc + 4096;
    const int b = r >> 12, s = r & 4095, n = s + 1;
    int* idxp = (int*)(ws + WS_IDX) + (size_t)r * 256;
    if (n <= 256) { for (int i = lane; i < 256; i += 64) idxp[i] = i < n ? i : -1; return; }
    const int kg = lane >> 4, c16 = lane & 15;
#pragma unroll
    for (int q = 0; q < 4; ++q) hist[lane + 64 * q] = 0u;
    LDS_WAIT();
    { const bf16_t* QI = (const bf16_t*)(ws + WS_QI); bf16x8 qa[2];
#pragma unroll
      for (int ks = 0; ks < 2; ++ks) qa[ks] = *(const bf16x8*)(QI + (size_t)r * 1024 + c16 * 64 + 32 * ks + 8 * kg);
      const f32x4 w4 = *(const f32x4*)((const float*)(ws + WS_WI) + (size_t)r * 16 + 4 * kg) * 0.03125f;
      const bf16_t* kb = (const bf16_t*)(ws + WS_KIF) + (size_t)b * 256 * 1024 + lane * 8;
      const int ntile = (n + 15) >> 4;
      constexpr int GT = 8;
      bf16x8 ga[GT][2], gb[GT][2];
#define IDX_LOAD(G, T0_) { _Pragma("unroll") for (int i = 0; i < GT; ++i) { const int Tn = min((T0_) + i, ntile - 1); G[i][0] = *(const bf16x8*)(kb + (size_t)Tn * 1024); G[i][1] = *(const bf16x8*)(kb + (size_t)Tn * 1024 + 512); } }
#define IDX_COMP(G, T0_) { _Pragma("unroll") for (int i = 0; i < GT; ++i) { const int T = (T0_) + i; if (T < ntile) { \
          f32x4 d = (f32x4){0.f, 0.f, 0.f, 0.f}; d = MFMA16(qa[0], G[i][0], d); d = MFMA16(qa[1], G[i][1], d); \
          float x = (fmaxf(d[0], 0.f) * w4[0] + fmaxf(d[1], 0.f) * w4[1]) + (fmaxf(d[2], 0.f) * w4[2] + fmaxf(d[3], 0.f) * w4[3]); \
          x = xsum32(xsum16(x)); const int key = 16 * T + c16; \
          if (kg == 0 && key < n) { const unsigned u = sortable(x); sc[key] = u; __hip_atomic_fetch_add(&hist[u >> 24], 1u, __ATOMIC_RELAXED, __HIP_MEMORY_SCOPE_WAVEFRONT); } } } }
      IDX_LOAD(ga, 0)
      for (int T0 = 0; T0 < ntile; T0 += 2 * GT) {
          IDX_LOAD(gb, T0 + GT) IDX_COMP(ga, T0)
          if (T0 + GT >= ntile) break;
          IDX_LOAD(ga, T0 + 2 * GT) IDX_COMP(gb, T0 + GT)
      }
#undef IDX_LOAD
#undef IDX_COMP
    }
    LDS_WAIT();
    const int n4 = (n + 3) >> 2;
    unsigned prefix = 0u, mask = 0u; int need = 256;
    for (int pass = 0; pass < 4; ++pass) { const int shift = 24 - 8 * pass;
        if (pass) {
#pragma unroll
            for (int q = 0; q < 4; ++q) hist[lane + 64 * q] = 0u;
            LDS_WAIT();
            for (int g = lane; g < n4; g += 64) { const u32x4 u4 = ((const LAS u32x4*)sc)[g];
#pragma unroll
                for (int e = 0; e < 4; ++e) { const unsigned u = u4[e]; if (4 * g + e < n && (u & mask) == prefix) __hip_atomic_fetch_add(&hist[(u >> shift) & 255u], 1u, __ATOMIC_RELAXED, __HIP_MEMORY_SCOPE_WAVEFRONT); } }
            LDS_WAIT();
        }
        const int h0 = hist[4 * lane], h1 = hist[4 * lane + 1], h2 = hist[4 * lane + 2], h3 = hist[4 * lane + 3]; const int ls = h0 + h1 + h2 + h3; int suf = ls;
#pragma unroll
        for (int o = 1; o < 64; o <<= 1) { const int t = __shfl_down(suf, o); if (lane + o < 64) suf += t; }
        int above = suf - ls, fb = -1, fn = 0;
        if (above < need && need <= above + h3) { fb = 4 * lane + 3; fn = need - above; } above += h3;
        if (above < need && need <= above + h2) { fb = 4 * lane + 2; fn = need - above; } above += h2;
        if (above < need && need <= above + h1) { fb = 4 * lane + 1; fn = need - above; } above += h1;
        if (above < need && need <= above + h0) { fb = 4 * lane + 0; fn = need - above; }
        const unsigned long long fm = __ballot(fb >= 0); const int src = fm ? __builtin_ctzll(fm) : 0;
        const unsigned bin = (unsigned)__builtin_amdgcn_readlane(fb, src); need = __builtin_amdgcn_readlane(fn, src);
        prefix |= bin << shift; mask |= 0xFFu << shift;
        LDS_WAIT();
    }
    const unsigned thr = prefix; const int need_eq = need; int run_gt = 0, run_eq = 0;
    const unsigned long long lm = (1ull << lane) - 1ull;
    for (int g0 = 0; g0 < n4; g0 += 64) {
        const int g = g0 + lane; u32x4 u4 = (u32x4){0u, 0u, 0u, 0u}; if (g < n4) u4 = ((const LAS u32x4*)sc)[g];
        bool gt[4], eq[4]; int pg = 0, pe = 0, tg = 0, te = 0;
#pragma unroll
        for (int e = 0; e < 4; ++e) { const bool in = 4 * g + e < n; gt[e] = in && u4[e] > thr; eq[e] = in && u4[e] == thr;
            const unsigned long long bg = __ballot(gt[e]), be = __ballot(eq[e]); pg += __popcll(bg & lm); pe += __popcll(be & lm); tg += __popcll(bg); te += __popcll(be); }
        int gb = run_gt + pg, eb = run_eq + pe;
#pragma unroll
        for (int e = 0; e < 4; ++e) { const int opos = gb + min(eb, need_eq); if ((gt[e] || (eq[e] && eb < need_eq)) && opos < 256) idxp[opos] = 4 * g + e; gb += gt[e] ? 1 : 0; eb += eq[e] ? 1 : 0; }
        run_gt += tg; run_eq += te;
    }
    LDS_WAIT();
}

constexpr int CW_Q0 = 8192;
DI void phase5(const Args& a, LAS unsigned char* lds, int qb = 0, int pm = 7) {
    const int tid = threadIdx.x, lane = tid & 63, wave = __builtin_amdgcn_readfirstlane(tid >> 6);
    unsigned* ctl = (unsigned*)(a.ws + WS_CTL);
    if (pm & 1) { const int bid = blockIdx.x, G = gridDim.x;
#pragma unroll 1
      for (int j = bid; j < TS; j += G) { idx_item_block(a, lds, TP + j); __syncthreads(); } }
    if (pm & 2) { LAS unsigned char* wl = lds + wave * 8192;
#pragma unroll 1
      for (;;) { const int it = q_next(ctl + CW_Q0 + qb, lane); if (it >= 128 + 8192) break;
          if (it < 128) { const int g = it & 1, db = it >> 2, tp = (it >> 1) & 1; cmp_item(a, wl, 2 + db, TP + db * 4 + 2 * tp, 8192 + 2 * tp, g, lane); }
          else { const int j = it - 128, g = j & 1, b = (j >> 1) & 1, tp = 2047 - (j >> 2); cmp_item(a, wl, b, b * 4096 + 2 * tp, 2 * tp, g, lane); } } }
    __syncthreads();
    if (pm & 4) { LAS unsigned char* wl = lds + wave * 17408;
#pragma unroll 1
      for (;;) { const int it = q_next(ctl + CW_Q0 + qb + 64, lane); if (it >= TP) break; const int b = it & 1, s = 4095 - (it >> 1); idx_item_wave(a, wl, b * 4096 + s, lane); } }
}

DI const float* win_ptr(const Args& a, const RowInfo& ri, int pos, int kv, int g) {
    const float* KW = (const float*)(a.ws + WS_KW);
    if (ri.pr) return KW + ((size_t)ri.b * 4096 + pos) * 256 + kv * 128 + g * 64;
    if (pos < 8192) return (const float*)a.in[I_SWIN] + (((size_t)ri.db * 512 + (pos - 7680)) * 2 + kv) * 128 + g * 64;
    return KW + ((size_t)TP + ri.db * 4 + (pos - 8192)) * 256 + kv * 128 + g * 64;
}
DI const float* slc_ptr(const Args& a, const RowInfo& ri, int pos, int c, int g) {
    if (ri.pr) return a.out + O_NSAP + (((size_t)ri.b * 4096 + pos) * 4 + c) * 128 + g * 64;
    if (pos < 8192) return (const float*)a.in[I_CNSA] + (((size_t)((const int*)a.in[I_PT])[ri.db * NPAGES + (pos >> 7)] * 128 + (pos & 127)) * 4 + c) * 128 + g * 64;
    return a.out + O_NSAS + (((size_t)ri.db * 4 + pos - 8192) * 4 + c) * 128 + g * 64;
}
constexpr float C64 = 0.125f * LOG2E, C128 = 0.08838834764831845f * LOG2E;
DI void nsa2_item_sample(const Args& a, LAS unsigned char* wl, int r, int g, int lane) {
    unsigned char* ws = a.ws;
    const RowInfo ri = rowinfo(r); const int qpos = ri.pos;
    const int kg = lane >> 4, c16 = lane & 15, hh = c16 & 7, head = g * 8 + hh;
    const int kpar = lane >> 5, kvoff = ((lane >> 4) & 1) * 128 + (lane & 15) * 4;
    bf16x8 qf[2];
    { const bf16_t* QR = (const bf16_t*)(ws + WS_QR);
#pragma unroll
      for (int ks = 0; ks < 2; ++ks) qf[ks] = *(const bf16x8*)(QR + (size_t)r * 1024 + head * 64 + 32 * ks + 8 * kg); }
    Flash<64> fw; flash_init(fw);
    Flash<64> fs; flash_init(fs);
    f32x4 rg[16];
    { const int lo = max(0, qpos - 511), b0 = lo & ~31, nst = ((qpos - b0) >> 5) + 1;
#define WLOAD(BASE) { _Pragma("unroll") for (int j = 0; j < 16; ++j) rg[j] = *(const f32x4*)(win_ptr(a, ri, min(max((BASE) + 2 * j + kpar, lo), qpos), 0, g) + kvoff); }
      WLOAD(b0)
      for (int st = 0; st < nst; ++st) { const int base = b0 + 32 * st;
          LDS_WAIT(); st64(wl, rg, lane);
          if (st + 1 < nst) WLOAD(base + 32)
          unsigned okm = 0u;
#pragma unroll
          for (int j = 0; j < 8; ++j) { const int p = base + kslot(kg, j); okm |= (p >= lo && p <= qpos) ? (1u << j) : 0u; }
          LDS_WAIT(); lds_step<64>(fw, qf, wl, okm, C64, lane);
      }
#undef WLOAD
    }
    { const int* selp = (const int*)(ws + WS_SEL) + ((size_t)r * 2 + g) * 16;
      const int sbl = lane < 16 ? selp[lane] : -1;
      const float* bptr = nullptr;
      if (sbl >= 0) { const int p0 = sbl * 64; bptr = p0 < 8192 ? (const float*)a.in[I_CNSA] + ((size_t)((const int*)a.in[I_PT])[ri.db * NPAGES + (p0 >> 7)] * 128 + (p0 & 127)) * 512 + 256 + g * 64
                                                                  : a.out + O_NSAS + (size_t)ri.db * 4 * 512 + 256 + g * 64; }
      const int sb2 = __shfl(sbl, lane >> 1); const int hbase = sb2 * 64 + (lane & 1) * 32;
      unsigned long long m = __ballot(lane < 32 && sb2 >= 0 && hbase <= qpos);
      int left = __popcll(m);
      if (left) {
          const unsigned long long plo = (unsigned long long)bptr;
#define SLOAD(L_) { const int L = (L_); const int bl = L >> 1; const unsigned long long pb64 = ((unsigned long long)(unsigned)__builtin_amdgcn_readlane((int)(plo >> 32), bl) << 32) | (unsigned)__builtin_amdgcn_readlane((int)plo, bl); \
          const int hb = __builtin_amdgcn_readlane(hbase, L); const float* bp = (const float*)pb64 + (size_t)(L & 1) * 32 * 512; \
          _Pragma("unroll") for (int j = 0; j < 16; ++j) { const int kk = min(2 * j + kpar, qpos - hb); rg[j] = *(const f32x4*)(bp + (size_t)kk * 512 + kvoff); } }
          int Lc = __builtin_ctzll(m); m &= m - 1ull;
          SLOAD(Lc)
          for (;;) {
              LDS_WAIT(); st64(wl, rg, lane);
              const int hb = __builtin_amdgcn_readlane(hbase, Lc);
              int Ln = 0; const bool more = m != 0ull;
              if (more) { Ln = __builtin_ctzll(m); m &= m - 1ull; SLOAD(Ln) }
              unsigned okm = 0u;
#pragma unroll
              for (int j = 0; j < 8; ++j) okm |= (hb + kslot(kg, j) <= qpos) ? (1u << j) : 0u;
              LDS_WAIT(); lds_step<64>(fs, qf, wl, okm, C64, lane);
              if (!more) break; Lc = Ln;
          }
#undef SLOAD
      } }
    LDS_WAIT();
    const float* GN = (const float*)(ws + WS_GN) + (size_t)r * 48;
    const float g0 = GN[head], g1 = GN[16 + head] * flash_linv(fs), g2 = GN[32 + head] * flash_linv(fw);
    const float* OC = (const float*)(ws + WS_OCMP) + (size_t)r * 1024 + head * 64 + 4 * kg;
    bf16_t* ON = (bf16_t*)(ws + WS_ONSA) + (size_t)r * 2048 + head * 64 + 4 * kg;
#pragma unroll
    for (int dt = 0; dt < 4; ++dt) { const f32x4 oc = *(const f32x4*)(OC + 16 * dt); const f32x4 o = oc * g0 + fs.o[dt] * g1 + fw.o[dt] * g2; if (c16 < 8) *(u32x2*)(ON + 16 * dt) = cvt4(o); }
}
DI void slc_walk(Flash<64>& fs, const bf16x8 (&qf)[2], const bf16_t* tb, const int* selp, int qpos, int lane) {
    const int kg = lane >> 4;
    const int sbl = lane < 32 ? selp[lane >> 1] : -1; const int Tl = 2 * sbl + (lane & 1);
    unsigned long long m = __ballot(lane < 32 && sbl >= 0 && 32 * Tl <= qpos);
    int left = __popcll(m);
    if (!left) return;
    Tile64 buf[3]; int Tq[3] = {0, 0, 0};
#define SLC_POP(i) { if (m) { Tq[i] = __builtin_amdgcn_readlane(Tl, __builtin_ctzll(m)); m &= m - 1ull; load_tile64(buf[i], tb + (size_t)Tq[i] * 8192, tb + (size_t)Tq[i] * 8192 + 2048, lane); } }
    SLC_POP(0) SLC_POP(1)
#define SLC_STEP(i) { SLC_POP(((i) + 2) % 3) const int T = Tq[i]; const bool full = 32 * T + 31 <= qpos; unsigned okm = 0xFFu; \
        if (!full) { okm = 0u; _Pragma("unroll") for (int j = 0; j < 8; ++j) okm |= (32 * T + kslot(kg, j) <= qpos) ? (1u << j) : 0u; } \
        flash_tile64(fs, qf, buf[i], full, okm, C64); if (--left == 0) break; }
    for (;;) { SLC_STEP(0) SLC_STEP(1) SLC_STEP(2) }
#undef SLC_STEP
#undef SLC_POP
}
DI void nsa2_item_pair(const Args& a, int r0, int g, int lane) {
    unsigned char* ws = a.ws;
    const int b = r0 >> 12, qpos0 = r0 & 4095;
    const int kg = lane >> 4, c16 = lane & 15, tl = c16 >> 3, hh = c16 & 7, head = g * 8 + hh, myrow = r0 + tl, qposc = qpos0 + tl;
    const bf16_t* QR = (const bf16_t*)(ws + WS_QR);
    const bf16_t* tb = (const bf16_t*)(ws + WS_NSAF) + (size_t)((b * 2 + g) * 128) * 8192;
    Flash<64> fw; flash_init(fw);
    { bf16x8 qf[2];
#pragma unroll
      for (int ks = 0; ks < 2; ++ks) qf[ks] = *(const bf16x8*)(QR + (size_t)myrow * 1024 + head * 64 + 32 * ks + 8 * kg);
      const int lo0 = max(0, qpos0 - 511), lo1 = max(0, qpos0 - 510), T0 = lo0 >> 5, T1 = (qpos0 + 1) >> 5, loc = max(0, qposc - 511);
      Tile64 buf[3]; int T = T0;
#define WIN_LD(i, TT_) { if ((TT_) <= T1) load_tile64(buf[i], tb + (size_t)(TT_) * 8192 + 4096, tb + (size_t)(TT_) * 8192 + 6144, lane); }
      WIN_LD(0, T0) WIN_LD(1, T0 + 1)
#define WIN_STEP(i) { WIN_LD(((i) + 2) % 3, T + 2) \
        const bool full = 32 * T >= lo1 && 32 * T + 31 <= qpos0; unsigned okm = 0xFFu; \
        if (!full) { okm = 0u; _Pragma("unroll") for (int j = 0; j < 8; ++j) { const int p = 32 * T + kslot(kg, j); okm |= (p >= loc && p <= qposc) ? (1u << j) : 0u; } } \
        flash_tile64(fw, qf, buf[i], full, okm, C64); if (++T > T1) break; }
      for (;;) { WIN_STEP(0) WIN_STEP(1) WIN_STEP(2) }
#undef WIN_LD
#undef WIN_STEP
    }
    Flash<64> fs0; flash_init(fs0);
    { bf16x8 qf[2];
#pragma unroll
      for (int ks = 0; ks < 2; ++ks) qf[ks] = *(const bf16x8*)(QR + (size_t)r0 * 1024 + head * 64 + 32 * ks + 8 * kg);
      slc_walk(fs0, qf, tb, (const int*)(ws + WS_SEL) + ((size_t)r0 * 2 + g) * 16, qpos0, lane); }
    Flash<64> fs1; flash_init(fs1);
    { bf16x8 qf[2];
#pragma unroll
      for (int ks = 0; ks < 2; ++ks) qf[ks] = *(const bf16x8*)(QR + (size_t)(r0 + 1) * 1024 + head * 64 + 32 * ks + 8 * kg);
      slc_walk(fs1, qf, tb, (const int*)(ws + WS_SEL) + ((size_t)(r0 + 1) * 2 + g) * 16, qpos0 + 1, lane); }
    const float* GN = (const float*)(ws + WS_GN) + (size_t)myrow * 48;
    const float li0 = flash_linv(fs0), li1 = flash_linv(fs1);
    const float g0 = GN[head], g1 = GN[16 + head] * (tl ? li1 : li0), g2 = GN[32 + head] * flash_linv(fw);
    const float* OC = (const float*)(ws + WS_OCMP) + (size_t)myrow * 1024 + head * 64 + 4 * kg;
    bf16_t* ON = (bf16_t*)(ws + WS_ONSA) + (size_t)myrow * 2048 + head * 64 + 4 * kg;
#pragma unroll
    for (int dt = 0; dt < 4; ++dt) { const f32x4 oc = *(const f32x4*)(OC + 16 * dt); const f32x4 os = tl ? fs1.o[dt] : fs0.o[dt]; *(u32x2*)(ON + 16 * dt) = cvt4(oc * g0 + os * g1 + fw.o[dt] * g2); }
}
constexpr int DSA_LSTRIDE = 528, DSA_WL = 32 * DSA_LSTRIDE + 1024 + 256;
DI void dsa_item(const Args& a, LAS unsigned char* wl, int r, int lane) {
    unsigned char* ws = a.ws;
    const RowInfo ri = rowinfo(r); const int nvalid = min(256, ri.pos + 1);
    const int kg = lane >> 4, c16 = lane & 15, hh = c16 & 7;
    bf16x8 qf[4];
    { const bf16_t* QB = (const bf16_t*)(ws + WS_QB);
#pragma unroll
      for (int ks = 0; ks < 4; ++ks) qf[ks] = *(const bf16x8*)(QB + (size_t)r * 1024 + hh * 128 + 32 * ks + 8 * kg); }
    const int* idxp = (const int*)(ws + WS_IDX) + (size_t)r * 256;
    Flash<128> f; flash_init(f);
    const int nst = (nvalid + 31) >> 5;
    LAS int* lidx = (LAS int*)(wl + 32 * DSA_LSTRIDE);
#pragma unroll
    for (int q = 0; q < 4; ++q) lidx[lane + 64 * q] = idxp[lane + 64 * q];
    LDS_WAIT();
    if (ri.pr) {
        const bf16_t* DB = (const bf16_t*)(ws + WS_DSAB) + (size_t)ri.b * 4096 * 256;
        const int hr = lane >> 5, ch = lane & 31;
        u32x4 rg[16];
#pragma unroll
        for (int i = 0; i < 16; ++i) { const int id = lidx[2 * i + hr]; rg[i] = *(const u32x4*)(DB + (size_t)max(id, 0) * 256 + ch * 8); }
        for (int st = 0; st < nst; ++st) {
            LDS_WAIT();
#pragma unroll
            for (int i = 0; i < 16; ++i) *(LAS u32x4*)(wl + (2 * i + hr) * DSA_LSTRIDE + ch * 16) = rg[i];
            unsigned okm = 0u;
#pragma unroll
            for (int j = 0; j < 8; ++j) okm |= (lidx[32 * st + kslot(kg, j)] >= 0) ? (1u << j) : 0u;
            if (st + 1 < nst) {
#pragma unroll
                for (int i = 0; i < 16; ++i) { const int id = lidx[32 * (st + 1) + 2 * i + hr]; rg[i] = *(const u32x4*)(DB + (size_t)max(id, 0) * 256 + ch * 8); } }
            LDS_WAIT();
            lds_step<128>(f, qf, wl, okm, C128, lane);
        }
    } else {
        LAS int* lpt = lidx + 256;
        lpt[lane] = ((const int*)a.in[I_PT])[ri.db * NPAGES + lane];
        LDS_WAIT();
        f32x4 rg[32];
#define DLOAD(ST) { _Pragma("unroll") for (int i = 0; i < 32; ++i) { const int id = max(lidx[32 * (ST) + i], 0); \
            const float* rp = id < 8192 ? (const float*)a.in[I_CDSA] + ((size_t)lpt[id >> 7] * 128 + (id & 127)) * 320 : a.out + O_DSAS + ((size_t)ri.db * 4 + id - 8192) * 320; rg[i] = *(const f32x4*)(rp + 4 * lane); } }
        DLOAD(0)
        for (int st = 0; st < nst; ++st) {
            LDS_WAIT(); st128(wl, rg, lane);
            unsigned okm = 0u;
#pragma unroll
            for (int j = 0; j < 8; ++j) okm |= (lidx[32 * st + kslot(kg, j)] >= 0) ? (1u << j) : 0u;
            if (st + 1 < nst) DLOAD(st + 1)
            LDS_WAIT();
            lds_step<128>(f, qf, wl, okm, C128, lane);
        }
#undef DLOAD
    }
    LDS_WAIT();
    const float inv = flash_linv(f);
    bf16_t* OD = (bf16_t*)(ws + WS_ONSA) + (size_t)r * 2048 + 1024 + hh * 128 + 4 * kg;
#pragma unroll
    for (int dt = 0; dt < 8; ++dt) if (c16 < 8) *(u32x2*)(OD + 16 * dt) = cvt4(f.o[dt] * inv);
}
DI void phase6(const Args& a, LAS unsigned char* lds, int qb = 0, int pm = 3) {
    const int tid = threadIdx.x, lane = tid & 63, wave = __builtin_amdgcn_readfirstlane(tid >> 6);
    unsigned* ctl = (unsigned*)(a.ws + WS_CTL);
#pragma unroll 1
    for (;;) { if (!(pm & 1)) break; const int it = q_next(ctl + CW_Q0 + qb + 128, lane); if (it >= 2 * TS + TP) break;
        if (it < 2 * TS) nsa2_item_sample(a, lds + wave * DSA_WL, TP + (it >> 1), it & 1, lane);
        else { const int j = it - 2 * TS, g = j & 1, b = (j >> 1) & 1, tp = 2047 - (j >> 2); nsa2_item_pair(a, b * 4096 + 2 * tp, g, lane); } }
    if (pm & 2) { LAS unsigned char* wl = lds + wave * DSA_WL;
#pragma unroll 1
      for (;;) { const int it = q_next(ctl + CW_Q0 + qb + 192, lane); if (it >= TT) break; dsa_item(a, wl, it < TS ? TP + it : it - TS, lane); } }
}

DI void phase11(const Args& a, LAS unsigned char* lds) {
    const int tid = threadIdx.x, lane = tid & 63, wave = __builtin_amdgcn_readfirstlane(tid >> 6);
    const int gw = blockIdx.x * NWAVES + wave, NGW = gridDim.x * NWAVES;
    unsigned char* ws = a.ws;
    const int kg = lane >> 4, c16 = lane & 15;
#pragma unroll 1
    for (int it = gw; it < 2048 + 128; it += NGW) {
        int myrow, h; const float* kvb; bool st_ok;
        if (it < 2048) { const int rg = it >> 2; h = it & 3; myrow = rg * 16 + c16; kvb = a.out + O_MEMP + (size_t)(rg >> 8) * 256 * 1024 + h * 128; st_ok = true; }
        else { const int j = it - 2048, db = j >> 2; h = j & 3; myrow = TP + db * 4 + (c16 & 3); kvb = (const float*)a.in[I_CMEM] + (size_t)db * 256 * 1024 + h * 128; st_ok = c16 < 4; }
        bf16x8 qf[4];
        { const bf16_t* QM = (const bf16_t*)(ws + WS_QMB);
#pragma unroll
          for (int ks = 0; ks < 4; ++ks) qf[ks] = *(const bf16x8*)(QM + (size_t)myrow * 512 + h * 128 + 32 * ks + 8 * kg); }
        Flash<128> f; flash_init(f);
        LAS unsigned char* wl = lds + wave * DSA_WL;
        f32x4 rg[32];
#define MLOAD(ST) { _Pragma("unroll") for (int i = 0; i < 32; ++i) rg[i] = *(const f32x4*)(kvb + (size_t)(32 * (ST) + i) * 1024 + (lane >> 5) * 512 + (lane & 31) * 4); }
        MLOAD(0)
        for (int st = 0; st < 8; ++st) {
            LDS_WAIT(); st128(wl, rg, lane);
            if (st + 1 < 8) MLOAD(st + 1)
            LDS_WAIT();
            lds_step<128>(f, qf, wl, 0xFFu, C128, lane);
        }
#undef MLOAD
        LDS_WAIT();
        const float inv = flash_linv(f);
        bf16_t* OM = (bf16_t*)(ws + WS_OM) + (size_t)myrow * 512 + h * 128 + 4 * kg;
#pragma unroll
        for (int dt = 0; dt < 8; ++dt) if (st_ok) *(u32x2*)(OM + 16 * dt) = cvt4(f.o[dt] * inv);
    }
}
DI f32x4 ldbf4(const bf16_t* p) { const u32x2 w = *(const u32x2*)p; f32x4 r; r.x = __uint_as_float(w.x << 16); r.y = __uint_as_float(w.x & 0xffff0000u); r.z = __uint_as_float(w.y << 16); r.w = __uint_as_float(w.y & 0xffff0000u); return r; }
struct EpiMerge {
    static constexpr bool HAS_MID = true;
    const bf16_t* GAB; bf16_t* MG;
    DI void mid(f32x4 (&acc)[2][2][4][2], const pg8::Unit& u, int wr, int wc, int fr, int fq) const {
        int z = 0; asm volatile("" : "+v"(z));
#pragma unroll
        for (int ai = 0; ai < 2; ++ai)
#pragma unroll
            for (int m = 0; m < 4; ++m) { const size_t r = (size_t)(u.pm * 256 + ai * 128 + wr * 64 + m * 16 + fr + z);
#pragma unroll
                for (int bj = 0; bj < 2; ++bj)
#pragma unroll
                    for (int n = 0; n < 2; ++n) { const int c = u.pn * 256 + bj * 128 + wc * 32 + n * 16 + 4 * fq;
                        const f32x4 ga = ldbf4(GAB + r * 4096 + c), gb = ldbf4(GAB + r * 4096 + 2048 + c); f32x4 q;
                        q.x = ga.x * __builtin_amdgcn_rcpf(fmaxf(gb.x, 1e-30f)); q.y = ga.y * __builtin_amdgcn_rcpf(fmaxf(gb.y, 1e-30f)); q.z = ga.z * __builtin_amdgcn_rcpf(fmaxf(gb.z, 1e-30f)); q.w = ga.w * __builtin_amdgcn_rcpf(fmaxf(gb.w, 1e-30f));
                        acc[ai][bj][m][n] *= q; }
                asm volatile("" ::: "memory"); }
    }
    DI void operator()(const f32x4 (&acc)[2][2][4][2], const pg8::Unit& u, int wr, int wc, int fr, int fq) const {
#pragma unroll
        for (int ai = 0; ai < 2; ++ai)
#pragma unroll
            for (int m = 0; m < 4; ++m) { const size_t r = (size_t)u.pm * 256 + ai * 128 + wr * 64 + m * 16 + fr;
#pragma unroll
                for (int bj = 0; bj < 2; ++bj)
#pragma unroll
                    for (int n = 0; n < 2; ++n) { const int c = u.pn * 256 + bj * 128 + wc * 32 + n * 16 + 4 * fq;
                        *(u32x2*)(MG + r * DM + c) = cvt4(acc[ai][bj][m][n] * ldbf4(GAB + r * 4096 + 2048 + c)); } }
    }
};
struct SplitOrder { int G, c, n, lda, ldb, kslice;
    DI bool next(int i, pg8::Unit& u) const { const int L = i * G + c; if (L >= n) return false; u.pm = 32; u.pn = L & 7; u.ks = L >> 3; return true; }
    DI size_t offA(const pg8::Unit& u) const { return ((size_t)TP * lda + (size_t)u.ks * kslice) * 2; }
    DI size_t offB(const pg8::Unit& u) const { return ((size_t)u.pn * 256 * ldb + (size_t)u.ks * kslice) * 2; }
};
struct FPartG { const bf16_t* GAB; float* part; DI void operator()(const pg8::Unit& u, int row, int col, f32x4 v) const { if (row < 128) { const int c = u.pn * 256 + col;
    const f32x4 g = ldbf4(GAB + (size_t)(TP + row) * 4096 + (u.ks < 4 ? 0 : 2048) + c); *(f32x4*)(part + ((size_t)u.ks * 128 + row) * DM + c) = v * g; } } };
DI void phase7(const Args& a, LAS unsigned char* lds) {
    unsigned char* ws = a.ws;
    { pg8::Gemm g{(const bf16_t*)(ws + WS_ONSA), (const bf16_t*)(ws + WS_BT_OA), DM, DM, DM};
      pg8::StaticOrder S; S.init(TP / 256, DM / 256, gridDim.x, blockIdx.x, DM, DM);
      EpiMerge E{(const bf16_t*)(ws + WS_GAB), (bf16_t*)(ws + WS_MG)};
      pg8::gemm_phase(lds, g, S, E); }
    { pg8::Gemm g{(const bf16_t*)(ws + WS_ONSA), (const bf16_t*)(ws + WS_BT_OA), DM, DM, 256};
      SplitOrder S{(int)gridDim.x, (int)blockIdx.x, 64, DM, DM, 256};
      pg8::EpiEach<FPartG> E{FPartG{(const bf16_t*)(ws + WS_GAB), (float*)(ws + WS_PART)}};
      pg8::gemm_phase(lds, g, S, E); }
}
DI void phase7b(const Args& a) {
    const int tid = threadIdx.x, lane = tid & 63, wave = __builtin_amdgcn_readfirstlane(tid >> 6);
    const int gw = blockIdx.x * NWAVES + wave, NGW = gridDim.x * NWAVES;
    for (int q = gw; q < TS; q += NGW) {
        f32x4 v[8];
#pragma unroll
        for (int j = 0; j < 8; ++j) v[j] = (f32x4){0.f, 0.f, 0.f, 0.f};
        for (int k = 0; k < 8; ++k) { const f32x4* pr = (const f32x4*)((const float*)(a.ws + WS_PART) + ((size_t)k * 128 + q) * DM) + lane;
#pragma unroll
            for (int j = 0; j < 8; ++j) v[j] += pr[64 * j]; }
        u32x2* o8 = (u32x2*)((bf16_t*)(a.ws + WS_MG) + (size_t)(TP + q) * DM) + lane;
#pragma unroll
        for (int j = 0; j < 8; ++j) o8[64 * j] = cvt4(v[j]);
    }
}
struct FResX { const float* xp; const float* xs; float* dst; DI void operator()(const pg8::Unit& u, int row, int col, f32x4 v) const { const int r = u.pm * 256 + row, c = u.pn * 256 + col;
    f32x4 o = (f32x4){0.f, 0.f, 0.f, 0.f}; if (r < TT) o = v + (r < TP ? *(const f32x4*)(xp + (size_t)r * DM + c) : *(const f32x4*)(xs + (size_t)(r - TP) * DM + c)); *(f32x4*)(dst + (size_t)r * DM + c) = o; } };
struct FResW { const float* base; float* dst; DI void operator()(const pg8::Unit& u, int row, int col, f32x4 v) const { const int r = u.pm * 256 + row, c = u.pn * 256 + col;
    f32x4 o = (f32x4){0.f, 0.f, 0.f, 0.f}; if (r < TT) o = v + *(const f32x4*)(base + (size_t)r * DM + c); *(f32x4*)(dst + (size_t)r * DM + c) = o; } };
struct FStoreBf { bf16_t* C; int ldc; DI void operator()(const pg8::Unit& u, int row, int col, f32x4 v) const { *(u32x2*)(C + (size_t)(u.pm * 256 + row) * ldc + u.pn * 256 + col) = cvt4(v); } };

struct FPart { float* part; DI void operator()(const pg8::Unit& u, int row, int col, f32x4 v) const { if (row < 128) *(f32x4*)(part + ((size_t)u.ks * 128 + row) * DM + u.pn * 256 + col) = v; } };
template <class F> DI void gemm_n2048(const Args& a, LAS unsigned char* lds, size_t ws_a, size_t ws_bt, int K, const F& f) {
    unsigned char* ws = a.ws;
    { pg8::Gemm g{(const bf16_t*)(ws + ws_a), (const bf16_t*)(ws + ws_bt), K, K, K};
      pg8::StaticOrder S; S.init(TP / 256, DM / 256, gridDim.x, blockIdx.x, K, K);
      pg8::EpiEach<F> E{f};
      pg8::gemm_phase(lds, g, S, E); }
    { pg8::Gemm g{(const bf16_t*)(ws + ws_a), (const bf16_t*)(ws + ws_bt), K, K, 256};
      SplitOrder S{(int)gridDim.x, (int)blockIdx.x, 8 * (K / 256), K, K, 256};
      pg8::EpiEach<FPart> E{FPart{(float*)(ws + WS_PART)}};
      pg8::gemm_phase(lds, g, S, E); }
}
DI void phase8(const Args& a, LAS unsigned char* lds) {
    gemm_n2048(a, lds, WS_MG, WS_BT_O, DM, FResX{(const float*)a.in[I_XP], (const float*)a.in[I_XS], (float*)(a.ws + WS_X1)});
}
DI void sample_row_sum(const Args& a, const float* base_row, int q, int S, int lane, f32x4 (&v)[8]) {
    const f32x4* br = (const f32x4*)base_row + lane;
#pragma unroll
    for (int j = 0; j < 8; ++j) v[j] = br[64 * j];
    for (int k = 0; k < S; ++k) { const f32x4* pr = (const f32x4*)((const float*)(a.ws + WS_PART) + ((size_t)k * 128 + q) * DM) + lane;
#pragma unroll
        for (int j = 0; j < 8; ++j) v[j] += pr[64 * j]; }
}
DI void phase_norm(const Args& a, size_t ws_x, const float* sbase, int S, int gidx) {
    const int tid = threadIdx.x, lane = tid & 63, wave = __builtin_amdgcn_readfirstlane(tid >> 6);
    const int gw = blockIdx.x * NWAVES + wave, NGW = gridDim.x * NWAVES;
    float* X = (float*)(a.ws + ws_x); const float* g = (const float*)a.in[I_NG] + gidx * DM; bf16_t* XN = (bf16_t*)(a.ws + WS_XN);
    for (int r = gw; r < TT; r += NGW) {
        if (r < TP) { rms_row_bf16(X + (size_t)r * DM, g, XN + (size_t)r * DM, lane); continue; }
        f32x4 v[8]; sample_row_sum(a, sbase + (size_t)(r - TP) * DM, r - TP, S, lane, v);
        float ss = 0.f; f32x4* xo = (f32x4*)(X + (size_t)r * DM) + lane;
#pragma unroll
        for (int j = 0; j < 8; ++j) { xo[64 * j] = v[j]; ss += (v[j].x * v[j].x + v[j].y * v[j].y) + (v[j].z * v[j].z + v[j].w * v[j].w); }
        const float rstd = rsqrtf(wave_sum(ss) * (1.f / 2048.f) + 1e-6f);
        const f32x4* gr = (const f32x4*)g + lane; u32x2* o8 = (u32x2*)(XN + (size_t)r * DM) + lane;
#pragma unroll
        for (int j = 0; j < 8; ++j) o8[64 * j] = cvt4(v[j] * rstd * gr[64 * j]);
    }
}
DI void phase10(const Args& a, LAS unsigned char* lds) {
    unsigned char* ws = a.ws;
    pg8::Gemm g{(const bf16_t*)(ws + WS_XN), (const bf16_t*)(ws + WS_BT_MQ), DM, DM, DM};
    pg8::StaticOrder S; S.init(MP / 256, 2, gridDim.x, blockIdx.x, DM, DM);
    pg8::EpiEach<FStoreBf> E{FStoreBf{(bf16_t*)(ws + WS_QMB), 512}};
    pg8::gemm_phase(lds, g, S, E);
}
DI void phase12(const Args& a, LAS unsigned char* lds) {
    gemm_n2048(a, lds, WS_OM, WS_BT_MO, 512, FResW{(const float*)(a.ws + WS_X1), (float*)(a.ws + WS_X2)});
}
DI void phase14(const Args& a, LAS unsigned char* lds) {
    unsigned char* ws = a.ws;
    pg8::Gemm g{(const bf16_t*)(ws + WS_XN), (const bf16_t*)(ws + WS_BT_UP), DM, DM, DM};
    pg8::StaticOrder S; S.init(MP / 256, DFF2 / 256, gridDim.x, blockIdx.x, DM, DM);
    pg8::EpiEach<FStoreBf> E{FStoreBf{(bf16_t*)(ws + WS_UB), DFF2}};
    pg8::gemm_phase(lds, g, S, E);
}
DI void phase15(const Args& a, LAS unsigned char* lds) {
    const int tid = threadIdx.x, lane = tid & 63, wave = __builtin_amdgcn_readfirstlane(tid >> 6);
    const int gw = blockIdx.x * NWAVES + wave, NGW = gridDim.x * NWAVES;
    unsigned char* ws = a.ws;
    const bf16_t* U = (const bf16_t*)(ws + WS_UB); bf16_t* ACT = (bf16_t*)(ws + WS_ACT);
    const float* cw = (const float*)a.in[I_CVW]; const float* cb = (const float*)a.in[I_CVB];
    constexpr int NRUN = TP / 32 + 32, NCH = DFF / 256;
#pragma unroll 1
    for (int it = gw; it < NRUN * NCH; it += NGW) {
        const int run = it / NCH, ch = it % NCH, c = 256 * ch + 4 * lane;
        int r0, nrow, t0; const float* st = nullptr; float* cout = nullptr; int cfirst = 1 << 30;
        if (run < TP / 32) { r0 = run * 32; nrow = 32; t0 = r0 & 4095; if (t0 == SEQ - 32) { cfirst = 30; cout = a.out + O_CONVP + (size_t)(r0 >> 12) * 2 * DFF2; } }
        else { const int db = run - TP / 32; r0 = TP + db * 4; nrow = 4; t0 = 0; st = (const float*)a.in[I_SCONV] + (size_t)db * 2 * DFF2; cfirst = 2; cout = a.out + O_CONVS + (size_t)db * 2 * DFF2; }
        f32x4 pb[2], w0[2], w1[2], w2[2], u1[2], u2[2];
#pragma unroll
        for (int hf = 0; hf < 2; ++hf) { const int cc = c + hf * DFF;
            pb[hf] = *(const f32x4*)(cb + cc); w0[hf] = *(const f32x4*)(cw + cc); w1[hf] = *(const f32x4*)(cw + DFF2 + cc); w2[hf] = *(const f32x4*)(cw + 2 * DFF2 + cc);
            if (st) { u2[hf] = *(const f32x4*)(st + cc); u1[hf] = *(const f32x4*)(st + DFF2 + cc); }
            else { u1[hf] = t0 >= 1 ? ldbf4(U + (size_t)(r0 - 1) * DFF2 + cc) : (f32x4){0.f, 0.f, 0.f, 0.f}; u2[hf] = t0 >= 2 ? ldbf4(U + (size_t)(r0 - 2) * DFF2 + cc) : (f32x4){0.f, 0.f, 0.f, 0.f}; } }
        f32x4 nx[2] = {ldbf4(U + (size_t)r0 * DFF2 + c), ldbf4(U + (size_t)r0 * DFF2 + c + DFF)};
        for (int i = 0; i < nrow; ++i) {
            const f32x4 u0[2] = {nx[0], nx[1]};
            if (i + 1 < nrow) { nx[0] = ldbf4(U + (size_t)(r0 + i + 1) * DFF2 + c); nx[1] = ldbf4(U + (size_t)(r0 + i + 1) * DFF2 + c + DFF); }
            const f32x4 gt = pb[0] + u2[0] * w0[0] + u1[0] * w1[0] + u0[0] * w2[0], up = pb[1] + u2[1] * w0[1] + u1[1] * w1[1] + u0[1] * w2[1];
            f32x4 o; o.x = gt.x * sigmoidf_(gt.x) * up.x; o.y = gt.y * sigmoidf_(gt.y) * up.y; o.z = gt.z * sigmoidf_(gt.z) * up.z; o.w = gt.w * sigmoidf_(gt.w) * up.w;
            *(u32x2*)(ACT + (size_t)(r0 + i) * DFF + c) = cvt4(o);
            if (i >= cfirst) { *(f32x4*)(cout + (size_t)(i - cfirst) * DFF2 + c) = u0[0]; *(f32x4*)(cout + (size_t)(i - cfirst) * DFF2 + c + DFF) = u0[1]; }
            u2[0] = u1[0]; u2[1] = u1[1]; u1[0] = u0[0]; u1[1] = u0[1];
        }
    }
}
DI void phase16(const Args& a, LAS unsigned char* lds) {
    gemm_n2048(a, lds, WS_ACT, WS_BT_DN, DFF, FResW{(const float*)(a.ws + WS_X2), (float*)(a.ws + WS_X3)});
}
DI void phase17(const Args& a) {
    const int tid = threadIdx.x, lane = tid & 63, wave = __builtin_amdgcn_readfirstlane(tid >> 6);
    const int gw = blockIdx.x * NWAVES + wave, NGW = gridDim.x * NWAVES;
    const float* X3 = (const float*)(a.ws + WS_X3); const f32x4* gr = (const f32x4*)a.in[I_FG] + lane;
    for (int r = gw; r < TT; r += NGW) {
        const f32x4* xr = (const f32x4*)(X3 + (size_t)r * DM) + lane; f32x4 v[8]; float s = 0.f;
        if (r < TP) {
#pragma unroll
            for (int j = 0; j < 8; ++j) v[j] = xr[64 * j];
        } else sample_row_sum(a, (const float*)(a.ws + WS_X2) + (size_t)r * DM, r - TP, DFF / 256, lane, v);
#pragma unroll
        for (int j = 0; j < 8; ++j) s += (v[j].x * v[j].x + v[j].y * v[j].y) + (v[j].z * v[j].z + v[j].w * v[j].w);
        const float rstd = rsqrtf(wave_sum(s) * (1.f / 2048.f) + 1e-6f);
        f32x4* o = (f32x4*)(a.out + (r < TP ? O_YP + (size_t)r * DM : O_YS + (size_t)(r - TP) * DM)) + lane;
#pragma unroll
        for (int j = 0; j < 8; ++j) o[64 * j] = v[j] * rstd * gr[64 * j];
    }
}
#define PHASES_REST \
    if (IN(3)) { phase3(args, lds); } SEAM(3); \
    if (IN(4)) { phase4(args, lds); } SEAM(4); \
    if (IN(5)) { phase5(args, lds); } SEAM(5); \
    if (IN(6)) { phase6(args, lds); } SEAM(6); \
    if (IN(7)) { phase7(args, lds); } SEAM(7); \
    if (IN(8)) { phase7b(args); } SEAM(8); \
    if (IN(9)) { phase8(args, lds); } SEAM(9); \
    if (IN(10)) { phase_norm(args, WS_X1, (const float*)args.in[I_XS], DM / 256, 1); } SEAM(10); \
    if (IN(11)) { phase10(args, lds); } SEAM(11); \
    if (IN(12)) { phase11(args, lds); } SEAM(12); \
    if (IN(13)) { phase12(args, lds); } SEAM(13); \
    if (IN(14)) { phase_norm(args, WS_X2, (const float*)(args.ws + WS_X1) + (size_t)TP * DM, 512 / 256, 3); } SEAM(14); \
    if (IN(15)) { phase14(args, lds); } SEAM(15); \
    if (IN(16)) { phase15(args, lds); } SEAM(16); \
    if (IN(17)) { phase16(args, lds); } SEAM(17); \
    if (IN(18)) { phase17(args); }
#ifndef MK_N_LAUNCHES
#define MK_N_LAUNCHES 1
#endif
constexpr int N_PHASES = 19;
__global__ void __launch_bounds__(NTHR, 2) mk_fwd(Args args) {
    extern __shared__ __attribute__((aligned(16))) unsigned char lds_raw[];
    LAS unsigned char* lds = (LAS unsigned char*)lds_raw;
    volatile LAS unsigned* MISC = (volatile LAS unsigned*)(lds + MISC_OFF);
    const int tid = threadIdx.x;
    for (int u = tid; u < 64; u += NTHR) ((LAS unsigned*)(lds + MISC_OFF))[u] = 0u;
    __syncthreads();
    unsigned* ctl = (unsigned*)(args.ws + WS_CTL);
    XcdBarrier bar; bar.bar = ctl + CW_BAR; bar.x = 0; bar.st = nullptr;
    const bool use_bar = (args.ph_hi - args.ph_lo) > 1;
    if (use_bar) bar = xcd_barrier_post(ctl + CW_BAR, MISC + 8);
    const int lo = args.ph_lo, hi = args.ph_hi;
#define IN(k) (lo <= (k) && (k) < hi)
#define SEAM(k) do { if (IN(k) && IN((k) + 1)) xcd_barrier(bar); } while (0)
    if (IN(0)) { phase0(args, lds); } SEAM(0);
    if (IN(1)) { phase1(args, lds); } SEAM(1);
    if (IN(2)) { phase2(args, lds); } SEAM(2);
    PHASES_REST
#undef IN
#undef SEAM
}

extern "C" void kernel_launch(void* const* d_in, const int* in_sizes, int n_in, void* d_out, int out_size, void* d_ws, size_t ws_size, hipStream_t stream) {
    static int grid = 0;
    if (grid == 0) {
        if (n_in != N_IN || (size_t)out_size != O_END || ws_size < WS_END) { fprintf(stderr, "kernel_launch: unexpected shapes: n_in %d out %d ws %zu (need %zu)\n", n_in, out_size, ws_size, (size_t)WS_END); grid = -1; return; }
        int dev = 0, cus = 0, per_cu = 0;
        if (hipGetDevice(&dev) != hipSuccess || hipDeviceGetAttribute(&cus, hipDeviceAttributeMultiprocessorCount, dev) != hipSuccess) { grid = -1; return; }
        if (hipFuncSetAttribute((const void*)mk_fwd, hipFuncAttributeMaxDynamicSharedMemorySize, LDS_BYTES) != hipSuccess) { fprintf(stderr, "kernel_launch: hipFuncSetAttribute failed\n"); grid = -1; return; }
        if (hipOccupancyMaxActiveBlocksPerMultiprocessor(&per_cu, (const void*)mk_fwd, NTHR, LDS_BYTES) != hipSuccess || per_cu < 1) fprintf(stderr, "kernel_launch: occupancy query reports %d\n", per_cu);
        (void)hipGetLastError();
        grid = cus;
    }
    if (grid < 0) return;
    (void)hipMemsetAsync((char*)d_ws + WS_CTL, 0, CTL_BYTES, stream);
    Args a{};
    for (int i = 0; i < N_IN; ++i) a.in[i] = d_in[i];
    a.out = (float*)d_out; a.ws = (unsigned char*)d_ws;
#if MK_N_LAUNCHES == 1
    a.ph_lo = 0; a.ph_hi = N_PHASES;
    hipLaunchKernelGGL(mk_fwd, dim3(grid), dim3(NTHR), LDS_BYTES, stream, a);
#else
    for (int p = 0; p < N_PHASES; ++p) { a.ph_lo = p; a.ph_hi = p + 1; hipLaunchKernelGGL(mk_fwd, dim3(grid), dim3(NTHR), LDS_BYTES, stream, a); }
#endif
}
```

Measured before the change: 2.603 ms.

## Merge split-K tail into main GEMMs, pipeline weight transposes, bf16 projection buffer

Several unrelated changes. The dense GEMM and its split-K tail for the decode rows now run as one scheduled phase through a combined order with per-unit k-tile counts, which removes a separate phase and its tail imbalance. Weight transposes move into a software-pipelined loop that prefetches the next tile, with a generic decoder. The projection buffer is read as bf16, the wave reduction switches to DPP and permlane swaps, and a residual-plus-norm epilogue with atomic sum-of-squares buffers is added. The changes add complexity and carry some risk of inconsistency, since parts of the new epilogue and buffers appear wired in only partially.

```diff
diff --git a/kernel.hip b/kernel.hip
--- a/kernel.hip
+++ b/kernel.hip
@@ -72,7 +72,9 @@
 constexpr size_t WS_DSAB = WS_KIF + (size_t)2 * 256 * 1024 * 2;
 constexpr size_t WS_PART = WS_DSAB + (size_t)2 * 4096 * 256 * 2;
 constexpr size_t WS_KIFS = WS_PART + (size_t)22 * 128 * DM * 4;
-constexpr size_t WS_END = WS_KIFS + (size_t)32 * 513 * 1024 * 2;
+constexpr size_t WS_SS = WS_KIFS + (size_t)32 * 513 * 1024 * 2;
+constexpr size_t WS_RS = WS_SS + (size_t)2 * TP * 4;
+constexpr size_t WS_END = WS_RS + (size_t)2 * MP * 4;
 static_assert(WS_END < (size_t)2400 * 1024 * 1024, "ws map too large");
 constexpr int CW_BAR = 4096;
 
@@ -84,9 +86,11 @@
 DI float bf2f(bf16_t b) { return __uint_as_float(((unsigned)b) << 16); }
 DI bf16x8 cvt8(f32x4 a, f32x4 b) { u32x4 w; w.x = cvt_pk_bf16(a.x, a.y); w.y = cvt_pk_bf16(a.z, a.w); w.z = cvt_pk_bf16(b.x, b.y); w.w = cvt_pk_bf16(b.z, b.w); return __builtin_bit_cast(bf16x8, w); }
 DI u32x2 cvt4(f32x4 a) { u32x2 w; w.x = cvt_pk_bf16(a.x, a.y); w.y = cvt_pk_bf16(a.z, a.w); return w; }
+template <int CTRL> DI float dpp_f_(float x) { return __int_as_float(__builtin_amdgcn_update_dpp(0, __float_as_int(x), CTRL, 0xF, 0xF, true)); }
 DI float wave_sum(float v) {
-#pragma unroll
-    for (int o = 1; o < 64; o <<= 1) v += __shfl_xor(v, o);
+    v += dpp_f_<0xB1>(v); v += dpp_f_<0x4E>(v); v += dpp_f_<0x141>(v); v += dpp_f_<0x140>(v);
+    { const auto r = __builtin_amdgcn_permlane16_swap(__float_as_uint(v), __float_as_uint(v), false, false); v = __uint_as_float(r[0]) + __uint_as_float(r[1]); }
+    { const auto r = __builtin_amdgcn_permlane32_swap(__float_as_uint(v), __float_as_uint(v), false, false); v = __uint_as_float(r[0]) + __uint_as_float(r[1]); }
     return v;
 }
 DI f32x4 shfl_xor4(f32x4 v, int m) { f32x4 r; r.x = __shfl_xor(v.x, m); r.y = __shfl_xor(v.y, m); r.z = __shfl_xor(v.z, m); r.w = __shfl_xor(v.w, m); return r; }
@@ -112,6 +116,7 @@
     }
     __device__ __forceinline__ size_t offA(const Unit& u) const { return (size_t)u.pm * BM * lda * 2; }
     __device__ __forceinline__ size_t offB(const Unit& u) const { return (size_t)u.pn * BM * ldb * 2; }
+    __device__ __forceinline__ int ktiles(const Unit&, int K) const { return K; }
 };
 
 template <class F> struct EpiEach {
@@ -132,7 +137,6 @@
 template <class Epi, class Sched>
 __device__ __forceinline__ void gemm_phase(LAS unsigned char* lds, const Gemm g, const Sched& S, const Epi& E) {
     const int tid = threadIdx.x, wid = __builtin_amdgcn_readfirstlane(tid >> 6), lane = tid & 63, wr = wid >> 2, wc = wid & 3, fr = lane & 15, fq = lane >> 4;
-    const int nt = g.K / BK;
     unsigned voffA[2], voffB[2];
 #pragma unroll
     for (int i = 0; i < 2; ++i) { int R, C; stage_rc(tid * 16 + i * 8192, R, C); voffA[i] = (unsigned)(R * g.lda + C) * 2u; voffB[i] = (unsigned)(R * g.ldb + C) * 2u; }
@@ -172,6 +176,7 @@
     PG8_WAIT_V(6); PG8_BAR;
     for (;;) {
         const bool has_next = S.next(ui + 1, nxt);
+        const int nt = S.ktiles(cur, g.K) / BK;
         const char* nA = has_next ? (const char*)g.A + S.offA(nxt) : cA; const char* nB = has_next ? (const char*)g.Bt + S.offB(nxt) : cB;
         constexpr int NHALF = Epi::HAS_MID ? 2 : 1; const int tlen = nt / NHALF;
 #pragma unroll 1
@@ -306,6 +311,22 @@
         *(u32x4*)(WT + (size_t)(n0 + n) * ldw + k0 + 8 * c) = o; }
     LDS_WAIT();
 }
+struct TrItem { const float* W; bf16_t* WT; int N, ldw, k0, n0; };
+DI void tr_load(const TrItem& t, int lane, float (&v)[32]) {
+#pragma unroll
+    for (int i = 0; i < 32; ++i) v[i] = t.W[(size_t)(t.k0 + 2 * i + (lane >> 5)) * t.N + t.n0 + (lane & 31)];
+}
+DI void tr_store(const TrItem& t, LAS float* scr, int lane, const float (&v)[32]) {
+#pragma unroll
+    for (int i = 0; i < 32; ++i) scr[(2 * i + (lane >> 5)) * 33 + (lane & 31)] = v[i];
+    LDS_WAIT();
+    const int c = lane & 7;
+#pragma unroll
+    for (int j = 0; j < 4; ++j) { const int n = (lane >> 3) + 8 * j; const LAS float* s = scr + (8 * c) * 33 + n;
+        u32x4 o; o.x = cvt_pk_bf16(s[0 * 33], s[1 * 33]); o.y = cvt_pk_bf16(s[2 * 33], s[3 * 33]); o.z = cvt_pk_bf16(s[4 * 33], s[5 * 33]); o.w = cvt_pk_bf16(s[6 * 33], s[7 * 33]);
+        *(u32x4*)(t.WT + (size_t)(t.n0 + n) * t.ldw + t.k0 + 8 * c) = o; }
+    LDS_WAIT();
+}
 DI void rms_row_bf16(const float* xrow, const float* g, bf16_t* orow, int lane) {
     const f32x4* xr = (const f32x4*)xrow + lane; const f32x4* gr = (const f32x4*)g + lane;
     f32x4 v[8]; float s = 0.f;
@@ -319,13 +340,25 @@
 
 constexpr int NT_IN = 32 * 260, NT_OA = 16 * 64, NT_O = 32 * 64, NT_MQ = 32 * 16, NT_MKV = 32 * 32, NT_MO = 8 * 64, NT_UP = 32 * 352, NT_DN = 88 * 64, NT_C1 = 32 * 8;
 constexpr int N_PG = 32 * NPAGES, N_BP = 128, N_WC = 32 * 508;
-constexpr int PI_A = NT_IN + NT_MKV + TT + 512;
-constexpr int PI_B = PI_A + 2 * N_PG + 2 * NT_C1 + N_BP + N_WC;
-constexpr int PI_C = PI_B + NT_UP + NT_DN + NT_O + 2 * NT_OA + NT_MQ + NT_MO;
+constexpr int NT_ALL = NT_UP + NT_IN + NT_DN + NT_O + 2 * NT_OA + NT_MQ + NT_MKV + NT_MO + 2 * NT_C1;
+constexpr int PI_REST = TT + 512 + 2 * N_PG + N_BP + N_WC;
+DI TrItem tr_decode(const Args& a, int tix) {
+    unsigned char* ws = a.ws; int r = tix; const float* W; bf16_t* WT; int K, N, ldw;
+    if (r < NT_UP) { W = (const float*)a.in[I_WUP]; K = DM; N = DFF2; WT = (bf16_t*)(ws + WS_BT_UP); ldw = K; }
+    else if ((r -= NT_UP) < NT_IN) { W = (const float*)a.in[I_WIN]; K = DM; N = DIN; WT = (bf16_t*)(ws + WS_BT_IN); ldw = K; }
+    else if ((r -= NT_IN) < NT_DN) { W = (const float*)a.in[I_WDN]; K = DFF; N = DM; WT = (bf16_t*)(ws + WS_BT_DN); ldw = K; }
+    else if ((r -= NT_DN) < NT_O) { W = (const float*)a.in[I_WO]; K = DM; N = DM; WT = (bf16_t*)(ws + WS_BT_O); ldw = K; }
+    else if ((r -= NT_O) < NT_OA) { W = (const float*)a.in[I_WOA]; K = 1024; N = DM; WT = (bf16_t*)(ws + WS_BT_OA); ldw = 2048; }
+    else if ((r -= NT_OA) < NT_OA) { W = (const float*)a.in[I_WOB]; K = 1024; N = DM; WT = (bf16_t*)(ws + WS_BT_OA) + 1024; ldw = 2048; }
+    else if ((r -= NT_OA) < NT_MQ) { W = (const float*)a.in[I_WMQ]; K = DM; N = 512; WT = (bf16_t*)(ws + WS_BT_MQ); ldw = K; }
+    else if ((r -= NT_MQ) < NT_MKV) { W = (const float*)a.in[I_WMKV]; K = DM; N = 1024; WT = (bf16_t*)(ws + WS_BT_MKV); ldw = K; }
+    else if ((r -= NT_MKV) < NT_MO) { W = (const float*)a.in[I_WMO]; K = 512; N = DM; WT = (bf16_t*)(ws + WS_BT_MO); ldw = K; }
+    else if ((r -= NT_MO) < NT_C1) { W = (const float*)a.in[I_CW1]; K = 2048; N = 256; WT = (bf16_t*)(ws + WS_BT_C1); ldw = K; }
+    else { r -= NT_C1; W = (const float*)a.in[I_CW1] + (size_t)2048 * 256; K = 2048; N = 256; WT = (bf16_t*)(ws + WS_BT_C1) + (size_t)256 * 2048; ldw = K; }
+    const int nblk = N / 32; TrItem t; t.W = W; t.WT = WT; t.N = N; t.ldw = ldw; t.k0 = 64 * (r / nblk); t.n0 = 32 * (r % nblk); return t;
+}
 DI void prologue_item(const Args& a, LAS float* scr, int lane, int it) {
     unsigned char* ws = a.ws; int r = it;
-    if (r < NT_IN) { p0_transpose_item((const float*)a.in[I_WIN], DM, DIN, (bf16_t*)(ws + WS_BT_IN), scr, r, lane); return; } r -= NT_IN;
-    if (r < NT_MKV) { p0_transpose_item((const float*)a.in[I_WMKV], DM, 1024, (bf16_t*)(ws + WS_BT_MKV), scr, r, lane); return; } r -= NT_MKV;
     if (r < TT) {
         const float* xrow = r < TP ? (const float*)a.in[I_XP] + (size_t)r * DM : (const float*)a.in[I_XS] + (size_t)(r - TP) * DM;
         rms_row_bf16(xrow, (const float*)a.in[I_NG], (bf16_t*)(ws + WS_XN) + (size_t)r * DM, lane); return; } r -= TT;
@@ -336,7 +369,7 @@
         bf16_t* dst = (bf16_t*)(ws + WS_KCRAW) + KCS_OFF;
         const int c = lane >> 5, g = (lane >> 4) & 1, d0 = (lane & 15) * 4;
         bf16_t* drow = dst + ((size_t)((db * 2 + c) * 2 + g) * 8192 + pj * 128) * 64 + d0;
-#pragma unroll 8
+#pragma unroll 16
         for (int s = 0; s < 128; ++s) { const f32x4 v = *(const f32x4*)(src + (size_t)s * 512 + lane * 4); *(u32x2*)(drow + (size_t)s * 64) = cvt4(v); }
         return; } r -= N_PG;
     if (r < N_PG) {
@@ -344,12 +377,10 @@
         const float* src = (const float*)a.in[I_CDSA] + (size_t)page * 128 * 320 + 256;
         bf16_t* dst = (bf16_t*)(ws + WS_KIFS) + ((size_t)db * 513 + pj * 8) * 1024;
         const int sl = lane >> 4, d0 = (lane & 15) * 4;
-#pragma unroll 8
+#pragma unroll 16
         for (int i = 0; i < 32; ++i) { const int slot = 4 * i + sl; const f32x4 v = *(const f32x4*)(src + (size_t)slot * 320 + d0);
             *(u32x2*)(dst + ((size_t)(slot >> 4) * 2 + (d0 >> 5)) * 512 + (((d0 >> 3) & 3) * 16 + (slot & 15)) * 8 + ((d0 >> 2) & 1) * 4) = cvt4(v); }
         return; } r -= N_PG;
-    if (r < NT_C1) { p0_transpose_item((const float*)a.in[I_CW1], 2048, 256, (bf16_t*)(ws + WS_BT_C1), scr, r, lane); return; } r -= NT_C1;
-    if (r < NT_C1) { p0_transpose_item((const float*)a.in[I_CW1] + (size_t)2048 * 256, 2048, 256, (bf16_t*)(ws + WS_BT_C1) + (size_t)256 * 2048, scr, r, lane); return; } r -= NT_C1;
     if (r < N_BP) {
         const int kv = r >> 6, nch = (r >> 4) & 3, kch = r & 15, n = nch * 64 + lane;
         const float* pe = (const float*)a.in[I_PE] + (size_t)kv * 2048 + kch * 128; const float* w1 = (const float*)a.in[I_CW1] + ((size_t)kv * 2048 + kch * 128) * 256 + n;
@@ -357,34 +388,34 @@
 #pragma unroll 8
         for (int k = 0; k < 128; ++k) acc += pe[k] * w1[(size_t)k * 256];
         ((float*)(ws + WS_BPART))[(kch * 2 + kv) * 256 + n] = acc; return; } r -= N_BP;
-    if (r < N_WC) {
+    {
         const int db = r / 508, j = r % 508;
         const f32x4 v = *((const f32x4*)((const float*)a.in[I_SWIN] + ((size_t)db * 512 + j + 4) * 256) + lane);
-        *((f32x4*)(a.out + O_WINS + ((size_t)db * 512 + j) * 256) + lane) = v; return; } r -= N_WC;
-    if (r < NT_UP) { p0_transpose_item((const float*)a.in[I_WUP], DM, DFF2, (bf16_t*)(ws + WS_BT_UP), scr, r, lane); return; } r -= NT_UP;
-    if (r < NT_DN) { p0_transpose_item((const float*)a.in[I_WDN], DFF, DM, (bf16_t*)(ws + WS_BT_DN), scr, r, lane); return; } r -= NT_DN;
-    if (r < NT_O) { p0_transpose_item((const float*)a.in[I_WO], DM, DM, (bf16_t*)(ws + WS_BT_O), scr, r, lane); return; } r -= NT_O;
-    if (r < NT_OA) { p0_transpose_item((const float*)a.in[I_WOA], 1024, DM, (bf16_t*)(ws + WS_BT_OA), scr, r, lane, 2048); return; } r -= NT_OA;
-    if (r < NT_OA) { p0_transpose_item((const float*)a.in[I_WOB], 1024, DM, (bf16_t*)(ws + WS_BT_OA) + 1024, scr, r, lane, 2048); return; } r -= NT_OA;
-    if (r < NT_MQ) { p0_transpose_item((const float*)a.in[I_WMQ], DM, 512, (bf16_t*)(ws + WS_BT_MQ), scr, r, lane); return; } r -= NT_MQ;
-    p0_transpose_item((const float*)a.in[I_WMO], 512, DM, (bf16_t*)(ws + WS_BT_MO), scr, r, lane);
-}
-DI void prologue_fill(const Args& a, LAS unsigned char* lds, unsigned* ctr, int lo, int hi) {
-    const int tid = threadIdx.x, lane = tid & 63, wave = __builtin_amdgcn_readfirstlane(tid >> 6);
-    LAS float* scr = (LAS float*)(lds + wave * 16384);
-#pragma unroll 1
-    for (;;) { int v = 0; if (lane == 0) v = (int)__hip_atomic_fetch_add(ctr, 1u, __ATOMIC_RELAXED, __HIP_MEMORY_SCOPE_AGENT); const int it = lo + __builtin_amdgcn_readfirstlane(v); if (it >= hi) break; prologue_item(a, scr, lane, it); }
-}
-DI void phase0(const Args& a, LAS unsigned char* lds) {
+        *((f32x4*)(a.out + O_WINS + ((size_t)db * 512 + j) * 256) + lane) = v; }
+}
+DI void phase0(const Args& a, LAS unsigned char* lds, int pm = 3, int r0 = 0, int r1 = PI_REST) {
     const int tid = threadIdx.x, lane = tid & 63, wave = __builtin_amdgcn_readfirstlane(tid >> 6);
     const int gw = blockIdx.x * NWAVES + wave, NGW = gridDim.x * NWAVES;
     LAS float* scr = (LAS float*)(lds + wave * 16384);
     unsigned char* ws = a.ws;
+    if ((pm & 1) && gw < NT_ALL) {
+        float va[32], vb[32]; TrItem ta = tr_decode(a, gw), tb = ta; tr_load(ta, lane, va);
 #pragma unroll 1
-    for (int it = gw; it < PI_C; it += NGW) prologue_item(a, scr, lane, it);
+        for (int tix = gw; tix < NT_ALL; tix += 2 * NGW) {
+            const bool h1 = tix + NGW < NT_ALL; if (h1) { tb = tr_decode(a, tix + NGW); tr_load(tb, lane, vb); }
+            tr_store(ta, scr, lane, va);
+            if (!h1) break;
+            const bool h2 = tix + 2 * NGW < NT_ALL; if (h2) { ta = tr_decode(a, tix + 2 * NGW); tr_load(ta, lane, va); }
+            tr_store(tb, scr, lane, vb);
+        }
+    }
+    if (pm & 2) {
+#pragma unroll 1
+        for (int it = r0 + gw; it < r1; it += NGW) prologue_item(a, scr, lane, it); }
     { const size_t gt = (size_t)blockIdx.x * NTHR + tid, NG = (size_t)gridDim.x * NTHR; const u32x4 z = (u32x4){0u, 0u, 0u, 0u};
       u32x4* p1 = (u32x4*)((bf16_t*)(ws + WS_BT_IN) + (size_t)DIN * DM); u32x4* p2 = (u32x4*)((bf16_t*)(ws + WS_XN) + (size_t)TT * DM);
-      for (size_t i = gt; i < (size_t)128 * DM / 8; i += NG) { p1[i] = z; p2[i] = z; } }
+      for (size_t i = gt; i < (size_t)128 * DM / 8; i += NG) { p1[i] = z; p2[i] = z; }
+      float* ss = (float*)(ws + WS_SS); for (size_t i = gt; i < (size_t)2 * TP; i += NG) ss[i] = 0.f; }
 }
 
 DI f32x4 rope4(f32x4 v, f32x4 pv, int d0, int half, int tb, float cv, float sv) {
@@ -395,13 +426,14 @@
     const f32x4 lo = v * c - pv * s, hi = v * c + pv * s;
     return d0 < half ? lo : (d0 < 2 * half ? hi : v);
 }
+DI f32x4 ldbf4p(const bf16_t* p) { const u32x2 w = *(const u32x2*)p; f32x4 r; r.x = __uint_as_float(w.x << 16); r.y = __uint_as_float(w.x & 0xffff0000u); r.z = __uint_as_float(w.y << 16); r.w = __uint_as_float(w.y & 0xffff0000u); return r; }
 DI f32x4 sig4(f32x4 v) { f32x4 r; r.x = sigmoidf_(v.x); r.y = sigmoidf_(v.y); r.z = sigmoidf_(v.z); r.w = sigmoidf_(v.w); return r; }
 
 DI void phase2(const Args& a, LAS unsigned char* lds) {
     const int tid = threadIdx.x, lane = tid & 63, wave = __builtin_amdgcn_readfirstlane(tid >> 6);
     const int gw = blockIdx.x * NWAVES + wave, NGW = gridDim.x * NWAVES;
     unsigned char* ws = a.ws; float* out = a.out;
-    const float* P = (const float*)(ws + WS_P);
+    const bf16_t* P = (const bf16_t*)(ws + WS_P);
     bf16_t* QC = (bf16_t*)(ws + WS_QC); bf16_t* QR = (bf16_t*)(ws + WS_QR); bf16_t* QB = (bf16_t*)(ws + WS_QB); bf16_t* QI = (bf16_t*)(ws + WS_QI);
     float* GN = (float*)(ws + WS_GN); float* WI = (float*)(ws + WS_WI); bf16_t* GAB = (bf16_t*)(ws + WS_GAB); float* KW = (float*)(ws + WS_KW);
     bf16_t* KCP = (bf16_t*)(ws + WS_KCRAW); bf16_t* NSAF = (bf16_t*)(ws + WS_NSAF);
@@ -414,18 +446,18 @@
         const bool pr = r < TP; const int b = r >> 12, s = r & 4095, q = r - TP, db = q >> 2, tt = q & 3;
         const int pos = pr ? s : 8192 + tt;
         float cv, sv; { const float e = lane < 8 ? -(float)lane / 8.f : -(float)((lane - 8) & 15) / 16.f; const float inv = powf(500000.f, e); const float ang = (float)pos * inv; cv = cosf(ang); sv = sinf(ang); }
-        const float* Pr = P + (size_t)r * DINP;
+        const bf16_t* Pr = P + (size_t)r * DINP;
         f32x4 L_qa[4], L_kva[3], L_qb[4], L_qi[4], L_gm[16];
 #pragma unroll
-        for (int i = 0; i < 4; ++i) { L_qa[i] = *(const f32x4*)(Pr + C_QA + 256 * i + 4 * lane); L_qb[i] = *(const f32x4*)(Pr + C_QB + 256 * i + 4 * lane); L_qi[i] = *(const f32x4*)(Pr + C_QI + 256 * i + 4 * lane); }
-#pragma unroll
-        for (int i = 0; i < 3; ++i) L_kva[i] = *(const f32x4*)(Pr + C_KVA + 256 * i + 4 * lane);
-#pragma unroll
-        for (int i = 0; i < 16; ++i) L_gm[i] = *(const f32x4*)(Pr + C_GM + 256 * i + 4 * lane);
-        const f32x4 L_ga = lane < 12 ? *(const f32x4*)(Pr + C_GA + 4 * lane) : (f32x4){0.f, 0.f, 0.f, 0.f};
-        const f32x4 L_kvb = *(const f32x4*)(Pr + C_KVB + 4 * lane);
-        const f32x4 L_ki = lane < 16 ? *(const f32x4*)(Pr + C_KI + 4 * lane) : (f32x4){0.f, 0.f, 0.f, 0.f};
-        const f32x4 L_wi = lane < 4 ? *(const f32x4*)(Pr + C_WI + 4 * lane) : (f32x4){0.f, 0.f, 0.f, 0.f};
+        for (int i = 0; i < 4; ++i) { L_qa[i] = ldbf4p(Pr + C_QA + 256 * i + 4 * lane); L_qb[i] = ldbf4p(Pr + C_QB + 256 * i + 4 * lane); L_qi[i] = ldbf4p(Pr + C_QI + 256 * i + 4 * lane); }
+#pragma unroll
+        for (int i = 0; i < 3; ++i) L_kva[i] = ldbf4p(Pr + C_KVA + 256 * i + 4 * lane);
+#pragma unroll
+        for (int i = 0; i < 16; ++i) L_gm[i] = ldbf4p(Pr + C_GM + 256 * i + 4 * lane);
+        const f32x4 L_ga = lane < 12 ? ldbf4p(Pr + C_GA + 4 * lane) : (f32x4){0.f, 0.f, 0.f, 0.f};
+        const f32x4 L_kvb = ldbf4p(Pr + C_KVB + 4 * lane);
+        const f32x4 L_ki = lane < 16 ? ldbf4p(Pr + C_KI + 4 * lane) : (f32x4){0.f, 0.f, 0.f, 0.f};
+        const f32x4 L_wi = lane < 4 ? ldbf4p(Pr + C_WI + 4 * lane) : (f32x4){0.f, 0.f, 0.f, 0.f};
 #pragma unroll
         for (int i = 0; i < 4; ++i) { const int col = 256 * i + 4 * lane; const f32x4 v = L_qa[i]; const f32x4 pv = shfl_xor4(v, 2);
             const f32x4 rv = rope4(v, pv, (4 * lane) & 63, 8, 0, cv, sv);
@@ -479,14 +511,15 @@
     DI bool next(int i, pg8::Unit& u) const { const long L = (long)i * so.G + so.c; if (L < so.nwg) return so.at(L, u); const int j = (int)(L - so.nwg); if (j >= 8) return false; u.pm = j >> 2; u.pn = j & 3; u.ks = 1; return true; }
     DI size_t offA(const pg8::Unit& u) const { return (size_t)u.pm * 256 * DM * 2 + (u.ks ? (WS_MEMN - WS_XN) : 0); }
     DI size_t offB(const pg8::Unit& u) const { return (size_t)u.pn * 256 * DM * 2 + (u.ks ? (WS_BT_MKV - WS_BT_IN) : 0); }
+    DI int ktiles(const pg8::Unit&, int K) const { return K; }
 };
-struct FP1 { float* P; float* memkv; DI void operator()(const pg8::Unit& u, int row, int col, f32x4 v) const {
-    if (u.ks) *(f32x4*)(memkv + (size_t)(u.pm * 256 + row) * 1024 + u.pn * 256 + col) = v; else *(f32x4*)(P + (size_t)(u.pm * 256 + row) * DINP + u.pn * 256 + col) = v; } };
+struct FP1 { bf16_t* P; float* memkv; DI void operator()(const pg8::Unit& u, int row, int col, f32x4 v) const {
+    if (u.ks) *(f32x4*)(memkv + (size_t)(u.pm * 256 + row) * 1024 + u.pn * 256 + col) = v; else *(u32x2*)(P + (size_t)(u.pm * 256 + row) * DINP + u.pn * 256 + col) = cvt4(v); } };
 DI void phase1(const Args& a, LAS unsigned char* lds) {
     unsigned char* ws = a.ws;
     pg8::Gemm g{(const bf16_t*)(ws + WS_XN), (const bf16_t*)(ws + WS_BT_IN), DM, DM, DM};
     P1Order S; S.so.init(MP / 256, DINP / 256, gridDim.x, blockIdx.x, DM, DM);
-    pg8::EpiEach<FP1> E{FP1{(float*)(ws + WS_P), a.out + O_MEMP}};
+    pg8::EpiEach<FP1> E{FP1{(bf16_t*)(ws + WS_P), a.out + O_MEMP}};
     pg8::gemm_phase(lds, g, S, E);
 }
 struct CmpOrder { int G, c;
@@ -496,6 +529,7 @@
         else { const int s = rt - 4, db = s >> 2, g = (s >> 1) & 1, half = s & 1; e = KCS_OFF + ((size_t)((db * 2 + kv) * 2 + g) * 8192 + half * 4096) * 64; }
         return e * 2; }
     DI size_t offB(const pg8::Unit& u) const { return (size_t)u.pn * 256 * 2048 * 2; }
+    DI int ktiles(const pg8::Unit&, int K) const { return K; }
 };
 DI float gelu_tanh(float x) { const float u = 0.7978845608028654f * (x + 0.044715f * x * x * x); const float t = 1.f - 2.f / (1.f + __expf(2.f * u)); return 0.5f * x * (1.f + t); }
 struct FCmpH { const float* biasc; bf16_t* HC;
@@ -1142,8 +1176,9 @@
 DI f32x4 ldbf4(const bf16_t* p) { const u32x2 w = *(const u32x2*)p; f32x4 r; r.x = __uint_as_float(w.x << 16); r.y = __uint_as_float(w.x & 0xffff0000u); r.z = __uint_as_float(w.y << 16); r.w = __uint_as_float(w.y & 0xffff0000u); return r; }
 struct EpiMerge {
     static constexpr bool HAS_MID = true;
-    const bf16_t* GAB; bf16_t* MG;
+    const bf16_t* GAB; bf16_t* MG; float* part;
     DI void mid(f32x4 (&acc)[2][2][4][2], const pg8::Unit& u, int wr, int wc, int fr, int fq) const {
+        if (u.pm >= 32) return;
         int z = 0; asm volatile("" : "+v"(z));
 #pragma unroll
         for (int ai = 0; ai < 2; ++ai)
@@ -1159,6 +1194,15 @@
                 asm volatile("" ::: "memory"); }
     }
     DI void operator()(const f32x4 (&acc)[2][2][4][2], const pg8::Unit& u, int wr, int wc, int fr, int fq) const {
+        if (u.pm >= 32) {
+#pragma unroll
+            for (int m = 0; m < 4; ++m) { const int row = wr * 64 + m * 16 + fr;
+#pragma unroll
+                for (int bj = 0; bj < 2; ++bj)
+#pragma unroll
+                    for (int n = 0; n < 2; ++n) { const int c = u.pn * 256 + bj * 128 + wc * 32 + n * 16 + 4 * fq;
+                        const f32x4 g = ldbf4(GAB + (size_t)(TP + row) * 4096 + (u.ks < 4 ? 0 : 2048) + c); *(f32x4*)(part + ((size_t)u.ks * 128 + row) * DM + c) = acc[0][bj][m][n] * g; } }
+            return; }
 #pragma unroll
         for (int ai = 0; ai < 2; ++ai)
 #pragma unroll
@@ -1170,23 +1214,19 @@
                         *(u32x2*)(MG + r * DM + c) = cvt4(acc[ai][bj][m][n] * ldbf4(GAB + r * 4096 + 2048 + c)); } }
     }
 };
-struct SplitOrder { int G, c, n, lda, ldb, kslice;
-    DI bool next(int i, pg8::Unit& u) const { const int L = i * G + c; if (L >= n) return false; u.pm = 32; u.pn = L & 7; u.ks = L >> 3; return true; }
-    DI size_t offA(const pg8::Unit& u) const { return ((size_t)TP * lda + (size_t)u.ks * kslice) * 2; }
-    DI size_t offB(const pg8::Unit& u) const { return ((size_t)u.pn * 256 * ldb + (size_t)u.ks * kslice) * 2; }
+struct ComboOrder { pg8::StaticOrder so; int n, ld;
+    DI void init(int G, int c, int K) { so.init(TP / 256, DM / 256, G, c, K, K); n = 256 + 8 * (K / 256); ld = K; }
+    DI bool next(int i, pg8::Unit& u) const { const long L = (long)i * so.G + so.c; if (L < 256) return so.at(L, u); if (L >= n) return false; const int j = (int)L - 256; u.pm = 32; u.pn = j & 7; u.ks = j >> 3; return true; }
+    DI size_t offA(const pg8::Unit& u) const { return u.pm < 32 ? so.offA(u) : ((size_t)TP * ld + (size_t)u.ks * 256) * 2; }
+    DI size_t offB(const pg8::Unit& u) const { return u.pm < 32 ? so.offB(u) : ((size_t)u.pn * 256 * ld + (size_t)u.ks * 256) * 2; }
+    DI int ktiles(const pg8::Unit& u, int K) const { return u.pm < 32 ? K : 256; }
 };
-struct FPartG { const bf16_t* GAB; float* part; DI void operator()(const pg8::Unit& u, int row, int col, f32x4 v) const { if (row < 128) { const int c = u.pn * 256 + col;
-    const f32x4 g = ldbf4(GAB + (size_t)(TP + row) * 4096 + (u.ks < 4 ? 0 : 2048) + c); *(f32x4*)(part + ((size_t)u.ks * 128 + row) * DM + c) = v * g; } } };
 DI void phase7(const Args& a, LAS unsigned char* lds) {
     unsigned char* ws = a.ws;
-    { pg8::Gemm g{(const bf16_t*)(ws + WS_ONSA), (const bf16_t*)(ws + WS_BT_OA), DM, DM, DM};
-      pg8::StaticOrder S; S.init(TP / 256, DM / 256, gridDim.x, blockIdx.x, DM, DM);
-      EpiMerge E{(const bf16_t*)(ws + WS_GAB), (bf16_t*)(ws + WS_MG)};
-      pg8::gemm_phase(lds, g, S, E); }
-    { pg8::Gemm g{(const bf16_t*)(ws + WS_ONSA), (const bf16_t*)(ws + WS_BT_OA), DM, DM, 256};
-      SplitOrder S{(int)gridDim.x, (int)blockIdx.x, 64, DM, DM, 256};
-      pg8::EpiEach<FPartG> E{FPartG{(const bf16_t*)(ws + WS_GAB), (float*)(ws + WS_PART)}};
-      pg8::gemm_phase(lds, g, S, E); }
+    pg8::Gemm g{(const bf16_t*)(ws + WS_ONSA), (const bf16_t*)(ws + WS_BT_OA), DM, DM, DM};
+    ComboOrder S; S.init(gridDim.x, blockIdx.x, DM);
+    EpiMerge E{(const bf16_t*)(ws + WS_GAB), (bf16_t*)(ws + WS_MG), (float*)(ws + WS_PART)};
+    pg8::gemm_phase(lds, g, S, E);
 }
 DI void phase7b(const Args& a) {
     const int tid = threadIdx.x, lane = tid & 63, wave = __builtin_amdgcn_readfirstlane(tid >> 6);
@@ -1195,6 +1235,7 @@
         f32x4 v[8];
 #pragma unroll
         for (int j = 0; j < 8; ++j) v[j] = (f32x4){0.f, 0.f, 0.f, 0.f};
+#pragma unroll 2
         for (int k = 0; k < 8; ++k) { const f32x4* pr = (const f32x4*)((const float*)(a.ws + WS_PART) + ((size_t)k * 128 + q) * DM) + lane;
 #pragma unroll
             for (int j = 0; j < 8; ++j) v[j] += pr[64 * j]; }
@@ -1209,17 +1250,50 @@
     f32x4 o = (f32x4){0.f, 0.f, 0.f, 0.f}; if (r < TT) o = v + *(const f32x4*)(base + (size_t)r * DM + c); *(f32x4*)(dst + (size_t)r * DM + c) = o; } };
 struct FStoreBf { bf16_t* C; int ldc; DI void operator()(const pg8::Unit& u, int row, int col, f32x4 v) const { *(u32x2*)(C + (size_t)(u.pm * 256 + row) * ldc + u.pn * 256 + col) = cvt4(v); } };
 
-struct FPart { float* part; DI void operator()(const pg8::Unit& u, int row, int col, f32x4 v) const { if (row < 128) *(f32x4*)(part + ((size_t)u.ks * 128 + row) * DM + u.pn * 256 + col) = v; } };
+struct EpiResNorm {
+    static constexpr bool HAS_MID = false;
+    const float* base; float* dst; bf16_t* an; const float* gain; float* ss; float* part;
+    DI void operator()(const f32x4 (&acc)[2][2][4][2], const pg8::Unit& u, int wr, int wc, int fr, int fq) const {
+        if (u.pm >= 32) {
+#pragma unroll
+            for (int m = 0; m < 4; ++m) { const int row = wr * 64 + m * 16 + fr;
+#pragma unroll
+                for (int bj = 0; bj < 2; ++bj)
+#pragma unroll
+                    for (int n = 0; n < 2; ++n) *(f32x4*)(part + ((size_t)u.ks * 128 + row) * DM + u.pn * 256 + bj * 128 + wc * 32 + n * 16 + 4 * fq) = acc[0][bj][m][n]; }
+            return; }
+        const int c0 = u.pn * 256 + wc * 32 + 4 * fq;
+#pragma unroll
+        for (int ai = 0; ai < 2; ++ai)
+#pragma unroll
+            for (int m = 0; m < 4; ++m) { const size_t r = (size_t)u.pm * 256 + ai * 128 + wr * 64 + m * 16 + fr; float s = 0.f;
+#pragma unroll
+                for (int bj = 0; bj < 2; ++bj)
+#pragma unroll
+                    for (int n = 0; n < 2; ++n) { const size_t o = r * DM + c0 + bj * 128 + n * 16; const f32x4 x = acc[ai][bj][m][n] + *(const f32x4*)(base + o);
+                        *(f32x4*)(dst + o) = x; *(u32x2*)(an + o) = cvt4(x * *(const f32x4*)(gain + c0 + bj * 128 + n * 16)); s += (x.x * x.x + x.y * x.y) + (x.z * x.z + x.w * x.w); }
+                s = xsum32(xsum16(s));
+                if (fq == 0) __hip_atomic_fetch_add(ss + r, s, __ATOMIC_RELAXED, __HIP_MEMORY_SCOPE_AGENT);
+                asm volatile("" ::: "memory"); }
+    }
+};
+DI void gemm_resnorm(const Args& a, LAS unsigned char* lds, size_t ws_a, size_t ws_bt, int K, const float* base, size_t ws_dst, int gidx, int which) {
+    unsigned char* ws = a.ws;
+    pg8::Gemm g{(const bf16_t*)(ws + ws_a), (const bf16_t*)(ws + ws_bt), K, K, K};
+    ComboOrder S; S.init(gridDim.x, blockIdx.x, K);
+    EpiResNorm E{base, (float*)(ws + ws_dst), (bf16_t*)(ws + WS_XN), (const float*)a.in[I_NG] + gidx * DM, (float*)(ws + WS_SS) + (size_t)which * TP, (float*)(ws + WS_PART)};
+    pg8::gemm_phase(lds, g, S, E);
+}
+struct FStoreBfRs { bf16_t* C; int ldc; const float* rs; DI void operator()(const pg8::Unit& u, int row, int col, f32x4 v) const { const int r = u.pm * 256 + row;
+    *(u32x2*)(C + (size_t)r * ldc + u.pn * 256 + col) = cvt4(v * rs[r]); } };
+template <class F> struct FCombo { F f; float* part; DI void operator()(const pg8::Unit& u, int row, int col, f32x4 v) const {
+    if (u.pm < 32) f(u, row, col, v); else if (row < 128) *(f32x4*)(part + ((size_t)u.ks * 128 + row) * DM + u.pn * 256 + col) = v; } };
 template <class F> DI void gemm_n2048(const Args& a, LAS unsigned char* lds, size_t ws_a, size_t ws_bt, int K, const F& f) {
     unsigned char* ws = a.ws;
-    { pg8::Gemm g{(const bf16_t*)(ws + ws_a), (const bf16_t*)(ws + ws_bt), K, K, K};
-      pg8::StaticOrder S; S.init(TP / 256, DM / 256, gridDim.x, blockIdx.x, K, K);
-      pg8::EpiEach<F> E{f};
-      pg8::gemm_phase(lds, g, S, E); }
-    { pg8::Gemm g{(const bf16_t*)(ws + ws_a), (const bf16_t*)(ws + ws_bt), K, K, 256};
-      SplitOrder S{(int)gridDim.x, (int)blockIdx.x, 8 * (K / 256), K, K, 256};
-      pg8::EpiEach<FPart> E{FPart{(float*)(ws + WS_PART)}};
-      pg8::gemm_phase(lds, g, S, E); }
+    pg8::Gemm g{(const bf16_t*)(ws + ws_a), (const bf16_t*)(ws + ws_bt), K, K, K};
+    ComboOrder S; S.init(gridDim.x, blockIdx.x, K);
+    pg8::EpiEach<FCombo<F>> E{FCombo<F>{f, (float*)(ws + WS_PART)}};
+    pg8::gemm_phase(lds, g, S, E);
 }
 DI void phase8(const Args& a, LAS unsigned char* lds) {
     gemm_n2048(a, lds, WS_MG, WS_BT_O, DM, FResX{(const float*)a.in[I_XP], (const float*)a.in[I_XS], (float*)(a.ws + WS_X1)});
@@ -1228,11 +1302,12 @@
     const f32x4* br = (const f32x4*)base_row + lane;
 #pragma unroll
     for (int j = 0; j < 8; ++j) v[j] = br[64 * j];
+#pragma unroll 2
     for (int k = 0; k < S; ++k) { const f32x4* pr = (const f32x4*)((const float*)(a.ws + WS_PART) + ((size_t)k * 128 + q) * DM) + lane;
 #pragma unroll
         for (int j = 0; j < 8; ++j) v[j] += pr[64 * j]; }
 }
-DI void phase_norm(const Args& a, size_t ws_x, const float* sbase, int S, int gidx) {
+DI void phase_norm(const Args& a, size_t ws_x, const float* sbase, int S, int gidx, int which) {
     const int tid = threadIdx.x, lane = tid & 63, wave = __builtin_amdgcn_readfirstlane(tid >> 6);
     const int gw = blockIdx.x * NWAVES + wave, NGW = gridDim.x * NWAVES;
     float* X = (float*)(a.ws + ws_x); const float* g = (const float*)a.in[I_NG] + gidx * DM; bf16_t* XN = (bf16_t*)(a.ws + WS_XN);
@@ -1325,11 +1400,11 @@
     if (IN(7)) { phase7(args, lds); } SEAM(7); \
     if (IN(8)) { phase7b(args); } SEAM(8); \
     if (IN(9)) { phase8(args, lds); } SEAM(9); \
-    if (IN(10)) { phase_norm(args, WS_X1, (const float*)args.in[I_XS], DM / 256, 1); } SEAM(10); \
+    if (IN(10)) { phase_norm(args, WS_X1, (const float*)args.in[I_XS], DM / 256, 1, 0); } SEAM(10); \
     if (IN(11)) { phase10(args, lds); } SEAM(11); \
     if (IN(12)) { phase11(args, lds); } SEAM(12); \
     if (IN(13)) { phase12(args, lds); } SEAM(13); \
-    if (IN(14)) { phase_norm(args, WS_X2, (const float*)(args.ws + WS_X1) + (size_t)TP * DM, 512 / 256, 3); } SEAM(14); \
+    if (IN(14)) { phase_norm(args, WS_X2, (const float*)(args.ws + WS_X1) + (size_t)TP * DM, 512 / 256, 3, 1); } SEAM(14); \
     if (IN(15)) { phase14(args, lds); } SEAM(15); \
     if (IN(16)) { phase15(args, lds); } SEAM(16); \
     if (IN(17)) { phase16(args, lds); } SEAM(17); \
```

After: 2.531 ms. 2.8% less time.
